# Kernel tuning notes

Hardware: AMD Instinct MI355X
Metric: run time of the kernel (lower is better)

## Reference

```python
"""Hybrid autoregressive decoder trunk: DEPTH post-norm (DeepNorm) layers.
Each layer, with alpha = (2*DEPTH)^(1/4):
  x <- LN1(alpha*x + 0.5*SwiGLU_1(x))                         (macaron half-step FFN)
  p  = x @ W_in   (one combined projection, columns partitioned among head groups)
  x <- LN2(alpha*x + concat[RWKV7(p_A), MultiScalePool(p_B), NSA(p_C)] @ W_out)
  x <- LN3(alpha*x + 0.5*SwiGLU_2(x))                         (macaron half-step FFN)
All token mixers are causal. Input x: (BATCH, SEQ, D_MODEL) float32.
Output: (BATCH, SEQ, D_MODEL).
"""
import numpy as np
import jax
import jax.numpy as jnp
from jax import lax

D_MODEL = 2048
BATCH = 4
SEQ = 4096
DEPTH = 4

F32 = jnp.float32
HEAD_DIM = 64
D_MIX = D_MODEL
D_RWKV = (3 * D_MIX) // 8
D_POOL = D_MIX // 4
D_NSA = D_MIX - D_RWKV - D_POOL
RW_HEADS = D_RWKV // HEAD_DIM
RW_DECAY_LORA = 64
RW_A_LORA = 64
RW_GATE_LORA = 128
RW_GN_EPS = 64e-5
RW_COLS = 3 * D_RWKV + RW_DECAY_LORA + RW_A_LORA + RW_GATE_LORA
RW_SPLITS = (D_RWKV, 2 * D_RWKV, 3 * D_RWKV, 3 * D_RWKV + RW_DECAY_LORA,
             3 * D_RWKV + RW_DECAY_LORA + RW_A_LORA)
POOL_WINDOWS = (2, 4, 8, 16)
POOL_GROUP = D_POOL // 4
NSA_HEADS = D_NSA // HEAD_DIM
NSA_KV_HEADS = 3
NSA_GQA = NSA_HEADS // NSA_KV_HEADS
NSA_KV = NSA_KV_HEADS * HEAD_DIM
NSA_COLS = D_NSA + 6 * NSA_KV + 3 * NSA_HEADS
NSA_SPLITS = (D_NSA, D_NSA + NSA_KV, D_NSA + 2 * NSA_KV, D_NSA + 3 * NSA_KV,
              D_NSA + 4 * NSA_KV, D_NSA + 5 * NSA_KV, D_NSA + 6 * NSA_KV)
CMP_BLOCK = 32
CMP_STRIDE = 16
CMP_HIDDEN = 256
SEL_BLOCK = 64
SEL_TOPK = 16
FORCE_SCORE = 1e9
WINDOW = 512
Q_BLOCK = 128
SEL_Q_CHUNK = 64
ROPE_THETA = 500000.0
ROPE_DIM = HEAD_DIM // 4
D_FF = ((8 * D_MODEL // 3 + 127) // 128) * 128
IN_COLS = RW_COLS + D_POOL + NSA_COLS
ALPHA = (2 * DEPTH) ** 0.25
BETA = (8 * DEPTH) ** -0.25
LN_EPS = 1e-5


def layer_norm(x, g, b):
    xf = x.astype(F32)
    mu = xf.mean(-1, keepdims=True)
    var = jnp.square(xf - mu).mean(-1, keepdims=True)
    return ((xf - mu) * lax.rsqrt(var + LN_EPS) * g + b).astype(x.dtype)


def swiglu(x, w_up, w_down):
    a, b = jnp.split(x @ w_up, 2, axis=-1)
    return (jax.nn.silu(a) * b) @ w_down


def token_shift(t):
    return jnp.pad(t[:, :-1], ((0, 0), (1, 0), (0, 0)))


def partial_rope(x, pos):
    half = ROPE_DIM // 2
    inv_freq = ROPE_THETA ** (-jnp.arange(half, dtype=F32) / half)
    ang = pos.astype(F32)[:, None] * inv_freq
    cos, sin = jnp.cos(ang)[:, None, :], jnp.sin(ang)[:, None, :]
    x1, x2, xp = x[..., :half], x[..., half:ROPE_DIM], x[..., ROPE_DIM:]
    rot = jnp.concatenate([x1 * cos - x2 * sin, x2 * cos + x1 * sin], axis=-1)
    return jnp.concatenate([rot.astype(x.dtype), xp], axis=-1)


def masked_softmax(s, mask):
    s = jnp.where(mask, s.astype(F32), -jnp.inf)
    m = jnp.max(s, axis=-1, keepdims=True)
    m = jnp.where(jnp.isfinite(m), m, 0.0)
    e = jnp.where(mask, jnp.exp(s - m), 0.0)
    return e / jnp.maximum(e.sum(-1, keepdims=True), jnp.finfo(F32).tiny)


def rwkv7_mix(p, mu, w0, w2, a0, a2, g2, k_k, k_a, r_k, gn_g, gn_b):
    """RWKV-7 time mixing. p: (B, S, RW_COLS) -> (B, S, D_RWKV)."""
    B, S, _ = p.shape
    dt = p.dtype
    p = p + (token_shift(p) - p) * mu
    r, k, v, wl, al, gl = jnp.split(p, RW_SPLITS, axis=-1)
    w = -jax.nn.softplus(-(w0 + jnp.tanh(wl) @ w2).astype(F32)) - 0.5
    decay = jnp.exp(-jnp.exp(w))
    a = jax.nn.sigmoid((a0 + al @ a2).astype(F32))
    g = jax.nn.sigmoid(gl) @ g2

    def heads(t):
        return t.astype(F32).reshape(B, S, RW_HEADS, HEAD_DIM)

    kk = heads(k * k_k)
    kk = kk / jnp.maximum(jnp.linalg.norm(kk, axis=-1, keepdims=True), 1e-12)
    k_mod = k.astype(F32) * (1.0 + (a - 1.0) * k_a)
    r_h, k_h, v_h, w_h, a_h = heads(r), heads(k_mod), heads(v), heads(decay), heads(a)

    def step(state, inp):
        r_t, w_t, k_t, v_t, kk_t, a_t = inp
        sa = jnp.einsum('bhvk,bhk->bhv', state, kk_t)
        state = (state * w_t[:, :, None, :]
                 - sa[..., None] * (kk_t * a_t)[:, :, None, :]
                 + v_t[..., :, None] * k_t[..., None, :])
        return state, jnp.einsum('bhvk,bhk->bhv', state, r_t)

    xs = tuple(jnp.moveaxis(t, 1, 0) for t in (r_h, w_h, k_h, v_h, kk, a_h))
    state0 = jnp.zeros((B, RW_HEADS, HEAD_DIM, HEAD_DIM), F32)
    _, y = lax.scan(step, state0, xs)
    y = jnp.moveaxis(y, 0, 1)
    ym = y.mean(-1, keepdims=True)
    yv = jnp.square(y - ym).mean(-1, keepdims=True)
    y = ((y - ym) * lax.rsqrt(yv + RW_GN_EPS)).reshape(B, S, D_RWKV) * gn_g + gn_b
    bonus = (jnp.sum(r_h * k_h * r_k, axis=-1, keepdims=True) * v_h).reshape(B, S, D_RWKV)
    return ((y + bonus) * g).astype(dt)


def pool_mix(p, pool_w, pool_b, pool_scale):
    """Causal multi-scale pooling. p: (B, S, D_POOL) -> (B, S, D_POOL)."""
    B, S, _ = p.shape
    n_g = len(POOL_WINDOWS)
    pf = p.astype(F32).reshape(B, S, n_g, POOL_GROUP)
    cs = jnp.cumsum(pf, axis=1)
    t1 = jnp.arange(1, S + 1, dtype=F32)
    pooled = []
    for gi, win in enumerate(POOL_WINDOWS):
        c = cs[:, :, gi]
        lagged = jnp.pad(c, ((0, 0), (win, 0), (0, 0)))[:, :S]
        count = jnp.minimum(t1, float(win))[None, :, None]
        pooled.append((c - lagged) / count - pf[:, :, gi])
    z = jnp.stack(pooled, axis=2)
    z = jnp.einsum('bsgc,gcd->bsgd', z, pool_w) + pool_b.reshape(n_g, POOL_GROUP)
    z = z * pool_scale.reshape(n_g, POOL_GROUP)
    return z.reshape(B, S, D_POOL).astype(p.dtype)


def compress(blocks, pe, w1, w2):
    h = jnp.einsum('bnlhd,ldf->bnhf', blocks + pe[:, None, :], w1)
    return jax.nn.gelu(h) @ w2


def nsa_mix(p, pos, cmp_pe_k, cmp_pe_v, cmp_k_w1, cmp_k_w2, cmp_v_w1, cmp_v_w2, gate_b):
    """Native sparse attention. p: (B, S, NSA_COLS) -> (B, S, D_NSA)."""
    B, S, _ = p.shape
    dt = p.dtype
    q, kc, vc, ks, vs, kw, vw, gl = jnp.split(p, NSA_SPLITS, axis=-1)
    kv_shape = (B, S, NSA_KV_HEADS, HEAD_DIM)
    q = partial_rope(q.reshape(B, S, NSA_HEADS, HEAD_DIM), pos)
    q = q.reshape(B, S, NSA_KV_HEADS, NSA_GQA, HEAD_DIM) * (HEAD_DIM ** -0.5)
    kc, vc, vs, vw = (t.reshape(kv_shape) for t in (kc, vc, vs, vw))
    ks = partial_rope(ks.reshape(kv_shape), pos)
    kw = partial_rope(kw.reshape(kv_shape), pos)
    gates = jax.nn.sigmoid((gl + gate_b).astype(F32)).reshape(B, S, NSA_KV_HEADS, NSA_GQA, 3)

    n_cmp = (S - CMP_BLOCK) // CMP_STRIDE + 1
    cmp_start = np.arange(n_cmp) * CMP_STRIDE
    cmp_idx = cmp_start[:, None] + np.arange(CMP_BLOCK)[None, :]
    cmp_end = cmp_start + CMP_BLOCK - 1
    k_cmp = compress(kc[:, cmp_idx], cmp_pe_k, cmp_k_w1, cmp_k_w2)
    v_cmp = compress(vc[:, cmp_idx], cmp_pe_v, cmp_v_w1, cmp_v_w2)
    k_cmp = partial_rope(k_cmp, jnp.asarray(cmp_end))
    s_cmp = jnp.einsum('bshgd,bnhd->bshgn', q, k_cmp)
    mask_cmp = (jnp.asarray(cmp_end)[None, :] <= pos[:, None])[None, :, None, None, :]
    p_cmp = masked_softmax(s_cmp, mask_cmp)
    o_cmp = jnp.einsum('bshgn,bnhd->bshgd', p_cmp.astype(dt), v_cmp)

    n_sel = S // SEL_BLOCK
    k_sel = min(SEL_TOPK, n_sel)
    sel_start = np.arange(n_sel) * SEL_BLOCK
    overlap = np.clip(np.minimum(cmp_start[:, None] + CMP_BLOCK, sel_start[None, :] + SEL_BLOCK)
                      - np.maximum(cmp_start[:, None], sel_start[None, :]), 0, None) / CMP_BLOCK
    imp = jnp.einsum('bshgn,nj->bshj', p_cmp, jnp.asarray(overlap, F32))
    blk = jnp.arange(n_sel)[None, :]
    cur = (pos // SEL_BLOCK)[:, None]
    forced = (blk == 0) | (blk == cur) | (blk == cur - 1)
    score = jnp.where(forced[None, :, None, :], FORCE_SCORE, imp)
    score = jnp.where((blk <= cur)[None, :, None, :], score, -jnp.inf)
    top_val, top_idx = lax.top_k(score, k_sel)
    top_ok = top_val > -jnp.inf
    ks_blk = ks.reshape(B, n_sel, SEL_BLOCK, NSA_KV_HEADS, HEAD_DIM).transpose(0, 3, 1, 2, 4)
    vs_blk = vs.reshape(B, n_sel, SEL_BLOCK, NSA_KV_HEADS, HEAD_DIM).transpose(0, 3, 1, 2, 4)
    nc = S // SEL_Q_CHUNK
    b_ix = jnp.arange(B)[:, None, None, None]
    h_ix = jnp.arange(NSA_KV_HEADS)[None, None, :, None]
    tok = jnp.arange(SEL_BLOCK)

    def chunk_first(t):
        return jnp.moveaxis(t.reshape(B, nc, SEL_Q_CHUNK, *t.shape[2:]), 1, 0)

    def sel_chunk(args):
        qc, idx, ok, qpos = args
        kg = ks_blk[b_ix, h_ix, idx]
        vg = vs_blk[b_ix, h_ix, idx]
        kpos = idx[..., None] * SEL_BLOCK + tok
        mask = ok[..., None] & (kpos <= qpos[None, :, None, None, None])
        s = jnp.einsum('bchgd,bchkld->bchgkl', qc, kg)
        pr = masked_softmax(s.reshape(*s.shape[:4], -1), mask.reshape(*mask.shape[:3], 1, -1))
        return jnp.einsum('bchgn,bchnd->bchgd', pr.astype(dt),
                          vg.reshape(*vg.shape[:3], -1, HEAD_DIM))

    o_sel = lax.map(sel_chunk, (chunk_first(q), chunk_first(top_idx), chunk_first(top_ok),
                                pos.reshape(nc, SEL_Q_CHUNK)))
    o_sel = jnp.moveaxis(o_sel, 0, 1).reshape(B, S, NSA_KV_HEADS, NSA_GQA, HEAD_DIM)

    n_qb = S // Q_BLOCK
    span = WINDOW + Q_BLOCK
    win_idx = np.arange(n_qb)[:, None] * Q_BLOCK + np.arange(span)[None, :]
    pad = ((0, 0), (WINDOW, 0), (0, 0), (0, 0))
    kb = jnp.pad(kw, pad)[:, win_idx]
    vb = jnp.pad(vw, pad)[:, win_idx]
    kpos = (win_idx - WINDOW)[:, None, :]
    qpos = np.arange(S).reshape(n_qb, Q_BLOCK)[:, :, None]
    mask_w = (kpos >= 0) & (kpos <= qpos) & (kpos > qpos - WINDOW)
    qb = q.reshape(B, n_qb, Q_BLOCK, NSA_KV_HEADS, NSA_GQA, HEAD_DIM)
    s_w = jnp.einsum('bnqhgd,bnkhd->bnhgqk', qb, kb)
    p_w = masked_softmax(s_w, jnp.asarray(mask_w)[None, :, None, None])
    o_win = jnp.einsum('bnhgqk,bnkhd->bnqhgd', p_w.astype(dt), vb)
    o_win = o_win.reshape(B, S, NSA_KV_HEADS, NSA_GQA, HEAD_DIM)

    o = gates[..., 0:1] * o_cmp + gates[..., 1:2] * o_sel + gates[..., 2:3] * o_win
    return o.reshape(B, S, D_NSA).astype(dt)


def setup_inputs(seed: int = 0) -> dict:
    key = jax.random.key(seed)
    keys = iter(jax.random.split(key, 48))
    L = DEPTH

    def nrm(shape, scale):
        return scale * jax.random.normal(next(keys), shape, F32)

    def unif(shape, lo, hi):
        return jax.random.uniform(next(keys), shape, F32, lo, hi)

    return {
        "x": nrm((BATCH, SEQ, D_MODEL), 1.0),
        "ffn1_w_up": nrm((L, D_MODEL, 2 * D_FF), D_MODEL ** -0.5),
        "ffn1_w_down": nrm((L, D_FF, D_MODEL), BETA * D_FF ** -0.5),
        "ln1_g": 1.0 + nrm((L, D_MODEL), 0.02),
        "ln1_b": nrm((L, D_MODEL), 0.02),
        "w_in": nrm((L, D_MODEL, IN_COLS), D_MODEL ** -0.5),
        "rw_mu": unif((L, RW_COLS), 0.0, 1.0),
        "rw_w0": unif((L, D_RWKV), -6.0, -1.0),
        "rw_w2": nrm((L, RW_DECAY_LORA, D_RWKV), RW_DECAY_LORA ** -0.5),
        "rw_a0": nrm((L, D_RWKV), 0.1),
        "rw_a2": nrm((L, RW_A_LORA, D_RWKV), RW_A_LORA ** -0.5),
        "rw_g2": nrm((L, RW_GATE_LORA, D_RWKV), RW_GATE_LORA ** -0.5),
        "rw_k_k": 0.85 + nrm((L, D_RWKV), 0.02),
        "rw_k_a": 1.0 + nrm((L, D_RWKV), 0.02),
        "rw_r_k": nrm((L, RW_HEADS, HEAD_DIM), 0.1),
        "rw_gn_g": 1.0 + nrm((L, D_RWKV), 0.02),
        "rw_gn_b": nrm((L, D_RWKV), 0.02),
        "pool_w": nrm((L, len(POOL_WINDOWS), POOL_GROUP, POOL_GROUP), POOL_GROUP ** -0.5),
        "pool_b": nrm((L, D_POOL), 0.02),
        "pool_scale": 1.0 + nrm((L, D_POOL), 0.1),
        "nsa_cmp_pe_k": nrm((L, CMP_BLOCK, HEAD_DIM), 0.02),
        "nsa_cmp_pe_v": nrm((L, CMP_BLOCK, HEAD_DIM), 0.02),
        "nsa_cmp_k_w1": nrm((L, CMP_BLOCK, HEAD_DIM, CMP_HIDDEN), (CMP_BLOCK * HEAD_DIM) ** -0.5),
        "nsa_cmp_k_w2": nrm((L, CMP_HIDDEN, HEAD_DIM), CMP_HIDDEN ** -0.5),
        "nsa_cmp_v_w1": nrm((L, CMP_BLOCK, HEAD_DIM, CMP_HIDDEN), (CMP_BLOCK * HEAD_DIM) ** -0.5),
        "nsa_cmp_v_w2": nrm((L, CMP_HIDDEN, HEAD_DIM), CMP_HIDDEN ** -0.5),
        "nsa_gate_b": nrm((L, 3 * NSA_HEADS), 0.1),
        "w_out": nrm((L, D_MIX, D_MODEL), BETA * D_MIX ** -0.5),
        "ln2_g": 1.0 + nrm((L, D_MODEL), 0.02),
        "ln2_b": nrm((L, D_MODEL), 0.02),
        "ffn2_w_up": nrm((L, D_MODEL, 2 * D_FF), D_MODEL ** -0.5),
        "ffn2_w_down": nrm((L, D_FF, D_MODEL), BETA * D_FF ** -0.5),
        "ln3_g": 1.0 + nrm((L, D_MODEL), 0.02),
        "ln3_b": nrm((L, D_MODEL), 0.02),
    }


def reference(x, ffn1_w_up, ffn1_w_down, ln1_g, ln1_b, w_in, rw_mu, rw_w0, rw_w2, rw_a0,
              rw_a2, rw_g2, rw_k_k, rw_k_a, rw_r_k, rw_gn_g, rw_gn_b, pool_w, pool_b,
              pool_scale, nsa_cmp_pe_k, nsa_cmp_pe_v, nsa_cmp_k_w1, nsa_cmp_k_w2,
              nsa_cmp_v_w1, nsa_cmp_v_w2, nsa_gate_b, w_out, ln2_g, ln2_b, ffn2_w_up,
              ffn2_w_down, ln3_g, ln3_b):
    pos = jnp.arange(x.shape[1])
    for l in range(DEPTH):
        x = layer_norm(ALPHA * x + 0.5 * swiglu(x, ffn1_w_up[l], ffn1_w_down[l]), ln1_g[l], ln1_b[l])
        p = x @ w_in[l]
        p_rw, p_pool, p_nsa = jnp.split(p, (RW_COLS, RW_COLS + D_POOL), axis=-1)
        y_rw = rwkv7_mix(p_rw, rw_mu[l], rw_w0[l], rw_w2[l], rw_a0[l], rw_a2[l], rw_g2[l],
                         rw_k_k[l], rw_k_a[l], rw_r_k[l], rw_gn_g[l], rw_gn_b[l])
        y_pool = pool_mix(p_pool, pool_w[l], pool_b[l], pool_scale[l])
        y_nsa = nsa_mix(p_nsa, pos, nsa_cmp_pe_k[l], nsa_cmp_pe_v[l], nsa_cmp_k_w1[l],
                        nsa_cmp_k_w2[l], nsa_cmp_v_w1[l], nsa_cmp_v_w2[l], nsa_gate_b[l])
        y = jnp.concatenate([y_rw, y_pool, y_nsa], axis=-1) @ w_out[l]
        x = layer_norm(ALPHA * x + y, ln2_g[l], ln2_b[l])
        x = layer_norm(ALPHA * x + 0.5 * swiglu(x, ffn2_w_up[l], ffn2_w_down[l]), ln3_g[l], ln3_b[l])
    return x
```

## Files before the change

### kernel.hip

```cpp
#include <hip/hip_runtime.h>
#include <cstdio>
#include <cstdint>
namespace pg8 {
#define PG8_LAS __attribute__((address_space(3)))
typedef unsigned short bf16_t;
typedef short bf16x8 __attribute__((ext_vector_type(8)));
typedef float f32x4 __attribute__((ext_vector_type(4)));
typedef unsigned u32x4 __attribute__((ext_vector_type(4)));
constexpr int BM = 256, BK = 64, HALF = 128, HTB = HALF * BK * 2  , STAGE_BYTES = 8 * HTB, NXCD = 8, WGM = 8;

__host__ __device__ __forceinline__ int lds_byte(int r, int c) { const int st = (r >> 4) * 2 + (c >> 5), rr = r & 15, cc = c & 31, ob = rr * 64 + cc * 2; return st * 1024 + (ob ^ (((ob >> 9) & 1) << 5)); }
__host__ __device__ __forceinline__ void stage_rc(int b, int& R, int& C) { const int st = b / 1024, sb = b % 1024, swz = sb ^ (((sb >> 9) & 1) << 5); R = (st >> 1) * 16 + swz / 64; C = (st & 1) * 32 + (swz % 64) / 2; }
__host__ __device__ __forceinline__ int perm32(int rho) { const int n = rho >> 4, i = rho & 15; return 8 * (i >> 2) + 4 * n + (i & 3); }

struct Unit { int pm, pn; };
struct Gemm { const bf16_t* A; const bf16_t* Bt; int M, N, K; };

struct StaticOrder {
    int nM, nN, nwg, G, c;
    __host__ __device__ void init(int M, int N, int G_, int c_) { nM = M / BM; nN = N / BM; nwg = nM * nN; G = G_; c = c_; }
    __host__ __device__ bool next(int i, Unit& u) const {
        const long L = (long)i * G + c; if (L >= nwg) return false;
        int wgid = (int)L; { const int q = nwg / NXCD, r = nwg % NXCD, xcd = wgid % NXCD, off = wgid / NXCD; wgid = (xcd < r ? xcd * (q + 1) : r * (q + 1) + (xcd - r) * q) + off; }
        const int nig = WGM * nN, gid = wgid / nig, fm = gid * WGM, gsz = (nM - fm) < WGM ? (nM - fm) : WGM;
        u.pm = fm + ((wgid % nig) % gsz); u.pn = (wgid % nig) / gsz; return true;
    }
    __device__ __forceinline__ void a_ready(const Unit&) const {}
    __device__ __forceinline__ void done(const Unit&) const {}
};

__device__ __forceinline__ unsigned cvt_pk_bf16(float lo, float hi) { unsigned r; asm volatile("v_cvt_pk_bf16_f32 %0, %1, %2" : "=v"(r) : "v"(lo), "v"(hi)); return r; }
typedef float f32x2 __attribute__((ext_vector_type(2)));
struct EpiSwiGLU {
    static constexpr bool PERM = true, AFTER_DRAIN = false;
    bf16_t* H; int ldh;
    __device__ __forceinline__ void operator()(const f32x4 (&acc)[2][2][4][2], const Unit& u, int wr, int wc, int fr, int fq) const {
        const int row0 = u.pm * BM + wr * 64 + fr, col0 = u.pn * HALF + wc * 32 + 8 * fq;
#pragma unroll
        for (int ai = 0; ai < 2; ++ai)
#pragma unroll
            for (int m = 0; m < 4; ++m) { bf16_t* rowp = H + (size_t)(row0 + ai * HALF + m * 16) * ldh + col0;
                float hv[8];
#pragma unroll
                for (int n = 0; n < 2; ++n)
#pragma unroll
                    for (int i = 0; i < 4; ++i) { const float a = acc[ai][0][m][n][i], b = acc[ai][1][m][n][i];
                        const float e = __builtin_amdgcn_exp2f(a * -1.44269504089f); hv[n * 4 + i] = a * __builtin_amdgcn_rcpf(1.0f + e) * b; }
                u32x4 w; w.x = cvt_pk_bf16(hv[0], hv[1]); w.y = cvt_pk_bf16(hv[2], hv[3]); w.z = cvt_pk_bf16(hv[4], hv[5]); w.w = cvt_pk_bf16(hv[6], hv[7]);
                *(u32x4*)rowp = w; }
    }
};
struct EpiResid {
    static constexpr bool PERM = false, AFTER_DRAIN = false;
    const float* X; float* Y; int ldc; float alpha, s;
    __device__ __forceinline__ void operator()(const f32x4 (&acc)[2][2][4][2], const Unit& u, int wr, int wc, int fr, int fq) const {
        const int row0 = u.pm * BM + wr * 64 + fr, col0 = u.pn * BM + wc * 32 + 4 * fq;
#pragma unroll
        for (int ai = 0; ai < 2; ++ai)
#pragma unroll
            for (int m = 0; m < 4; ++m) { const size_t off = (size_t)(row0 + ai * HALF + m * 16) * ldc + col0;
#pragma unroll
                for (int bj = 0; bj < 2; ++bj)
#pragma unroll
                    for (int n = 0; n < 2; ++n) { const f32x4 xv = *(const f32x4*)(X + off + bj * HALF + n * 16); *(f32x4*)(Y + off + bj * HALF + n * 16) = xv * alpha + acc[ai][bj][m][n] * s; }
                asm volatile("" ::: "memory"); }
    }
};
struct EpiF32 {
    static constexpr bool PERM = false, AFTER_DRAIN = false;
    float* C; int ldc;
    __device__ __forceinline__ void operator()(const f32x4 (&acc)[2][2][4][2], const Unit& u, int wr, int wc, int fr, int fq) const {
        const int row0 = u.pm * BM + wr * 64 + fr, col0 = u.pn * BM + wc * 32 + 4 * fq;
#pragma unroll
        for (int ai = 0; ai < 2; ++ai)
#pragma unroll
            for (int m = 0; m < 4; ++m) { float* rowp = C + (size_t)(row0 + ai * HALF + m * 16) * ldc + col0;
#pragma unroll
                for (int bj = 0; bj < 2; ++bj)
#pragma unroll
                    for (int n = 0; n < 2; ++n) *(f32x4*)(rowp + bj * HALF + n * 16) = acc[ai][bj][m][n]; }
    }
};

template <class Epi, class Sched, bool ALIGN_EPI = false, bool SP2 = false>
__device__ __forceinline__ void gemm_phase(PG8_LAS unsigned char* lds, const Gemm g, const Sched& S, const Epi& E) {
    int tid_ = threadIdx.x; asm volatile("" : "+v"(tid_));
    const int tid = tid_, wid = __builtin_amdgcn_readfirstlane(tid >> 6), lane = tid & 63, wr = wid >> 2, wc = wid & 3, fr = lane & 15, fq = lane >> 4;
    const int K = g.K, nt = K / BK;
    unsigned voffA[2], voffB[2];
#pragma unroll
    for (int i = 0; i < 2; ++i) { int R, C; stage_rc(tid * 16 + i * 8192, R, C); const int Rb = Epi::PERM ? ((R & ~31) + perm32(R & 31)) : R;
        voffA[i] = (unsigned)(R * K + C) * 2u; voffB[i] = (unsigned)(Rb * K + C) * 2u; }
    const size_t kstep = (size_t)(BK * 2);
    const size_t hstep = (size_t)HALF * K * 2;
    const size_t tstep = 2 * hstep;
    const unsigned ldsw = (unsigned)wid * 1024u;
    const int aoff = lds_byte(wr * 64 + fr, fq * 8), boff = lds_byte(wc * 32 + fr, fq * 8);
#define PG8_SA(b, h) (((b) * 2 + (h)) * HTB)
#define PG8_SB(b, h) ((4 + (b) * 2 + (h)) * HTB)
#define PG8_STAGE(bufoff, gbase, voff) do { _Pragma("unroll") for (int _i = 0; _i < 2; ++_i) \
        __builtin_amdgcn_global_load_lds((const unsigned*)((const char*)(gbase) + (voff)[_i]), (PG8_LAS unsigned*)(lds + (bufoff) + ldsw + _i * 8192), 16, 0, 0); } while (0)
#define PG8_LDA(dst, b, h) do { _Pragma("unroll") for (int m = 0; m < 4; ++m) _Pragma("unroll") for (int k = 0; k < 2; ++k) dst[m][k] = *(const PG8_LAS bf16x8*)(lds + PG8_SA(b, h) + aoff + m * 2048 + k * 1024); } while (0)
#define PG8_LDB(dst, b, h) do { _Pragma("unroll") for (int n = 0; n < 2; ++n) _Pragma("unroll") for (int k = 0; k < 2; ++k) dst[n][k] = *(const PG8_LAS bf16x8*)(lds + PG8_SB(b, h) + boff + n * 2048 + k * 1024); } while (0)
#define PG8_MMA(ai, bj, At, Bt) do { __builtin_amdgcn_s_setprio(1); _Pragma("unroll") for (int m = 0; m < 4; ++m) _Pragma("unroll") for (int n = 0; n < 2; ++n) _Pragma("unroll") for (int k = 0; k < 2; ++k) \
        acc[ai][bj][m][n] = __builtin_amdgcn_mfma_f32_16x16x32_bf16(Bt[n][k], At[m][k], acc[ai][bj][m][n], 0, 0, 0); __builtin_amdgcn_s_setprio(0); } while (0)
#define PG8_WAIT_V(n) asm volatile("s_waitcnt vmcnt(" #n ")" ::: "memory")
#define PG8_WAIT_L(n) asm volatile("s_waitcnt lgkmcnt(" #n ")" ::: "memory")
#define PG8_BAR __builtin_amdgcn_s_barrier()
#define PG8_SCHED __builtin_amdgcn_sched_barrier(0)
    Unit cur, nxt; int ui = 0;
    if (!S.next(0, cur)) return;
    f32x4 acc[2][2][4][2];
#pragma unroll
    for (int a = 0; a < 2; ++a)
#pragma unroll
        for (int b = 0; b < 2; ++b)
#pragma unroll
            for (int m = 0; m < 4; ++m)
#pragma unroll
                for (int n = 0; n < 2; ++n) acc[a][b][m][n] = (f32x4){0.f, 0.f, 0.f, 0.f};
    bf16x8 At[4][2], B0[2][2], B1[2][2];
    const char* cA = (const char*)g.A + (size_t)cur.pm * tstep; const char* cB = (const char*)g.Bt + (size_t)cur.pn * tstep;
    S.a_ready(cur);
    if constexpr (SP2) {
        PG8_STAGE(PG8_SB(0, 0), cB, voffB); PG8_STAGE(PG8_SB(0, 1), cB + hstep, voffB); PG8_STAGE(PG8_SA(0, 0), cA, voffA); PG8_STAGE(PG8_SA(0, 1), cA + hstep, voffA);
        if (wr == 1) PG8_BAR;
        PG8_WAIT_V(2); PG8_BAR;
        PG8_STAGE(PG8_SB(1, 0), cB + kstep, voffB); PG8_STAGE(PG8_SA(1, 0), cA + kstep, voffA); PG8_STAGE(PG8_SB(1, 1), cB + hstep + kstep, voffB);
        PG8_WAIT_V(6); PG8_BAR;
    } else {
        PG8_STAGE(PG8_SB(0, 0), cB, voffB); PG8_STAGE(PG8_SA(0, 0), cA, voffA); PG8_STAGE(PG8_SB(0, 1), cB + hstep, voffB); PG8_STAGE(PG8_SA(0, 1), cA + hstep, voffA);
        if (wr == 1) PG8_BAR;
        PG8_WAIT_V(4); PG8_BAR;
        PG8_STAGE(PG8_SB(1, 0), cB + kstep, voffB); PG8_STAGE(PG8_SA(1, 0), cA + kstep, voffA); PG8_STAGE(PG8_SB(1, 1), cB + hstep + kstep, voffB);
        PG8_WAIT_V(6); PG8_BAR;
    }
    for (;;) {
        const bool has_next = S.next(ui + 1, nxt);
        const char* nA = has_next ? (const char*)g.A + (size_t)nxt.pm * tstep : cA; const char* nB = has_next ? (const char*)g.Bt + (size_t)nxt.pn * tstep : cB;
        for (int t = 0; t < nt; t += 2) {
            const bool last = (t == nt - 2);
            const char* a1 = cA + (size_t)(t + 1) * kstep;
            const char* a2 = last ? nA : cA + (size_t)(t + 2) * kstep; const char* b2 = last ? nB : cB + (size_t)(t + 2) * kstep;
            const char* a3 = a2 + kstep; const char* b3 = b2 + kstep;
            if (last && has_next) S.a_ready(nxt);
            if constexpr (SP2) {
            PG8_LDB(B0, 0, 0); PG8_LDB(B1, 0, 1); PG8_SCHED; PG8_LDA(At, 0, 0); PG8_STAGE(PG8_SA(1, 1), a1 + hstep, voffA);
            PG8_WAIT_V(8); PG8_WAIT_L(0); PG8_BAR; PG8_MMA(0, 0, At, B0); PG8_MMA(0, 1, At, B1); PG8_BAR; PG8_SCHED;
            PG8_LDA(At, 0, 1); PG8_STAGE(PG8_SB(0, 0), b2, voffB); PG8_STAGE(PG8_SB(0, 1), b2 + hstep, voffB); PG8_STAGE(PG8_SA(0, 0), a2, voffA);
            PG8_WAIT_V(8); PG8_WAIT_L(0); PG8_BAR; PG8_MMA(1, 0, At, B0); PG8_MMA(1, 1, At, B1); PG8_BAR; PG8_SCHED;
            PG8_LDB(B0, 1, 0); PG8_LDB(B1, 1, 1); PG8_SCHED; PG8_LDA(At, 1, 0); PG8_STAGE(PG8_SA(0, 1), a2 + hstep, voffA);
            PG8_WAIT_V(8); PG8_WAIT_L(0); PG8_BAR; PG8_MMA(0, 0, At, B0); PG8_MMA(0, 1, At, B1); PG8_BAR; PG8_SCHED;
            PG8_LDA(At, 1, 1); PG8_STAGE(PG8_SB(1, 0), b3, voffB); PG8_STAGE(PG8_SB(1, 1), b3 + hstep, voffB); PG8_STAGE(PG8_SA(1, 0), a3, voffA);
            PG8_WAIT_V(8); PG8_WAIT_L(0); PG8_BAR; PG8_MMA(1, 0, At, B0); PG8_MMA(1, 1, At, B1); PG8_BAR; PG8_SCHED;
            } else {
            PG8_LDB(B0, 0, 0); PG8_SCHED; PG8_LDA(At, 0, 0); PG8_STAGE(PG8_SA(1, 1), a1 + hstep, voffA);
            PG8_WAIT_L(8); PG8_BAR; PG8_WAIT_L(0); PG8_MMA(0, 0, At, B0); PG8_BAR; PG8_SCHED;
            PG8_LDB(B1, 0, 1); PG8_STAGE(PG8_SB(0, 0), b2, voffB);
            PG8_BAR; PG8_WAIT_L(0); PG8_MMA(0, 1, At, B1); PG8_BAR;
            PG8_LDA(At, 0, 1); PG8_STAGE(PG8_SA(0, 0), a2, voffA);
            PG8_BAR; PG8_WAIT_L(0); PG8_MMA(1, 0, At, B0); PG8_BAR; PG8_SCHED;
            PG8_STAGE(PG8_SB(0, 1), b2 + hstep, voffB);
            PG8_WAIT_V(6); PG8_BAR; PG8_MMA(1, 1, At, B1); PG8_BAR;
            PG8_LDB(B0, 1, 0); PG8_SCHED; PG8_LDA(At, 1, 0); PG8_STAGE(PG8_SA(0, 1), a2 + hstep, voffA);
            PG8_WAIT_L(8); PG8_BAR; PG8_WAIT_L(0); PG8_MMA(0, 0, At, B0); PG8_BAR; PG8_SCHED;
            PG8_LDB(B1, 1, 1); PG8_STAGE(PG8_SB(1, 0), b3, voffB);
            PG8_BAR; PG8_WAIT_L(0); PG8_MMA(0, 1, At, B1); PG8_BAR;
            PG8_LDA(At, 1, 1); PG8_STAGE(PG8_SA(1, 0), a3, voffA);
            PG8_BAR; PG8_WAIT_L(0); PG8_MMA(1, 0, At, B0); PG8_BAR; PG8_SCHED;
            PG8_STAGE(PG8_SB(1, 1), b3 + hstep, voffB);
            PG8_WAIT_V(6); PG8_BAR; PG8_MMA(1, 1, At, B1); PG8_BAR;
            }
        }
        if constexpr (ALIGN_EPI) { if (wr == 0) PG8_BAR; }
        if constexpr (!Epi::AFTER_DRAIN) { E(acc, cur, wr, wc, fr, fq); S.done(cur); }
        if (!has_next) break;
#pragma unroll
        for (int a = 0; a < 2; ++a)
#pragma unroll
            for (int b = 0; b < 2; ++b)
#pragma unroll
                for (int m = 0; m < 4; ++m)
#pragma unroll
                    for (int n = 0; n < 2; ++n) acc[a][b][m][n] = (f32x4){0.f, 0.f, 0.f, 0.f};
        cur = nxt; cA = nA; cB = nB; ++ui;
        if constexpr (ALIGN_EPI) { if (wr == 1) PG8_BAR; }
    }
    PG8_WAIT_V(0);
    if constexpr (!ALIGN_EPI) { if (wr == 0) PG8_BAR; }
    PG8_BAR;
    if constexpr (Epi::AFTER_DRAIN) { E.fused(acc, cur, wr, wc, fr, fq, lds, wid, lane); S.done(cur); }
#undef PG8_SA
#undef PG8_SB
#undef PG8_STAGE
#undef PG8_LDA
#undef PG8_LDB
#undef PG8_MMA
#undef PG8_WAIT_V
#undef PG8_WAIT_L
#undef PG8_BAR
#undef PG8_SCHED
}
}

constexpr int NWAVES = 8, NTHR = 512;
constexpr int NB = 4, SEQ = 4096, DM = 2048, MTOK = NB * SEQ, NLAYER = 4;
constexpr int DFF = 5504, NUP = 2 * DFF;
constexpr int INC = 5028, INP = 5120;
constexpr int DRW = 768, RWC = 2560, PO_POOL = 2560, DPOOL = 512, PO_NSA = 3072;
constexpr int PO_Q = PO_NSA, PO_KC = PO_NSA + 768, PO_VC = PO_KC + 192, PO_KS = PO_VC + 192, PO_VS = PO_KS + 192, PO_KW = PO_VS + 192, PO_VW = PO_KW + 192, PO_GL = PO_VW + 192;
static_assert(PO_GL + 36 == INC, "W_in column map");
constexpr int NCMP = 255, NCMPP = 256;
constexpr float ALPHA = 1.6817928305074290f;
constexpr float LN_EPS = 1e-5f, GN_EPS = 64e-5f;
constexpr int NPH = 1 + 14 * NLAYER;

constexpr size_t MiB = 1u << 20;
constexpr size_t WS_CTL = 0, CTL_ZERO_BYTES = 1 * MiB;
constexpr size_t WS_ROPE = 1 * MiB;
constexpr size_t WS_KC = 2 * MiB, WS_VC = 2 * MiB + 512 * 1024;
constexpr size_t WS_SC = 3 * MiB;
constexpr size_t WS_WUP1 = 8 * MiB, WS_WDN1 = 51 * MiB, WS_WIN = WS_WDN1 + 21 * MiB + 512 * 1024, WS_WOUT = WS_WIN + 20 * MiB, WS_WUP2 = WS_WOUT + 8 * MiB, WS_WDN2 = WS_WUP2 + 43 * MiB;
constexpr size_t WS_XB = 165 * MiB;
static_assert(WS_WDN2 + (size_t)DM * DFF * 2 <= WS_XB, "weights map");
constexpr size_t WS_CAT = 229 * MiB;
constexpr size_t WS_QR = 293 * MiB;
constexpr size_t WS_KS = 317 * MiB, WS_KW = 323 * MiB, WS_VS = 329 * MiB, WS_VW = 335 * MiB;
constexpr size_t WS_P = 341 * MiB;
constexpr size_t WS_H = 661 * MiB;
constexpr size_t WS_Y = 833 * MiB;
constexpr size_t WS_SV = WS_H;
constexpr size_t SV_STRIDE = 48 * MiB;
static_assert(WS_SV + 6 * SV_STRIDE <= WS_Y + 128 * MiB, "scan overlay");
constexpr size_t WS_G = 961 * MiB, WS_YS = 1009 * MiB;
constexpr size_t WS_VST = 1057 * MiB, WS_VWT = 1063 * MiB;
constexpr size_t WS_VCT = 6 * MiB;
constexpr size_t WS_SW = 1069 * MiB;
constexpr size_t WS_W2T = WS_SW, WS_A2T = WS_W2T + 768 * 64 * 2, WS_G2T = WS_A2T + 768 * 64 * 2, WS_PWT = WS_G2T + 768 * 128 * 2;
constexpr size_t WS_W1T = WS_PWT + 4 * 128 * 128 * 2, WS_W2CT = WS_W1T + 2 * 256 * 2048 * 2, WS_CBIAS = WS_W2CT + 2 * 64 * 256 * 2;
constexpr size_t WS_SPREC = 1073 * MiB;
constexpr size_t SPREC_BYTES = 15360, WS_END = WS_SPREC + (size_t)NB * 12 * 256 * SPREC_BYTES + MiB;
static_assert(WS_CBIAS + 2 * 256 * 4 <= WS_END, "small weights map");

constexpr int LDS_SCRATCH = 147456;
constexpr int LDS_BYTES = LDS_SCRATCH + 1024, MISC_OFF = LDS_SCRATCH + 320;

#define GAS __attribute__((address_space(1)))
#define LAS __attribute__((address_space(3)))
typedef unsigned short bf16;
typedef float f32x4 __attribute__((ext_vector_type(4)));
typedef float f32x2 __attribute__((ext_vector_type(2)));
typedef unsigned u32x4 __attribute__((ext_vector_type(4)));
typedef unsigned u32x2 __attribute__((ext_vector_type(2)));
#define LDS_WAIT() asm volatile("s_waitcnt lgkmcnt(0)" ::: "memory")
__device__ __forceinline__ unsigned f2bf(float f) { unsigned u = __builtin_bit_cast(unsigned, f); return (u + 0x7fffu + ((u >> 16) & 1u)) >> 16; }
__device__ __forceinline__ unsigned pk2(float lo, float hi) { return f2bf(lo) | (f2bf(hi) << 16); }
__device__ __forceinline__ float bf2f(unsigned short b) { return __builtin_bit_cast(float, ((unsigned)b) << 16); }
__device__ __forceinline__ float wave_sum(float v) {
#pragma unroll
    for (int o = 1; o < 64; o <<= 1) v += __shfl_xor(v, o);
    return v;
}
__device__ __forceinline__ float wave_max(float v) {
#pragma unroll
    for (int o = 1; o < 64; o <<= 1) v = fmaxf(v, __shfl_xor(v, o));
    return v;
}
__device__ __forceinline__ float sigmoidf_(float x) { return 1.0f / (1.0f + expf(-x)); }
template <int CTRL> __device__ __forceinline__ float dpp_f(float v) { return __builtin_bit_cast(float, __builtin_amdgcn_update_dpp(0, __builtin_bit_cast(int, v), CTRL, 0xF, 0xF, true)); }
__device__ __forceinline__ float row16_sum(float v) {
    v += dpp_f<0xB1>(v); v += dpp_f<0x4E>(v); v += dpp_f<0x141>(v); v += dpp_f<0x140>(v); return v;
}

#define XB_TMO      128
#define XB_XCNT(j)  (256  + 64 * (j))
#define XB_XSUB(j)  (1280 + 64 * (j))
#define XB_XGEN(j)  (2304 + 64 * (j))
#define XB_TOP      3328
#define XB_TOPGEN   3392
#define XCD_BAR_WORDS 3456
#define XB_SPIN_CAP (1u << 18)

__device__ __forceinline__ unsigned xb_ld(unsigned* p)              { return __hip_atomic_load(p, __ATOMIC_RELAXED, __HIP_MEMORY_SCOPE_AGENT); }
__device__ __forceinline__ unsigned xb_add(unsigned* p, unsigned v) { return __hip_atomic_fetch_add(p, v, __ATOMIC_RELAXED, __HIP_MEMORY_SCOPE_AGENT); }
__device__ __forceinline__ unsigned xb_xcc_id() { return (unsigned)__builtin_amdgcn_s_getreg((3 << 11) | 20) & 0xFu; }
#define XB_SPIN(cond, bar) do { unsigned _sp = 0; while (cond) { __builtin_amdgcn_s_sleep(1); \
    if ((++_sp & 255u) == 0u) { if (xb_ld(&(bar)[XB_TMO])) break; if (_sp > XB_SPIN_CAP) { atomicAdd(&(bar)[XB_TMO], 1u); break; } } } } while (0)

struct XcdBarrier {
    unsigned* bar; unsigned x;
    volatile LAS unsigned* st;
};

__device__ __forceinline__ XcdBarrier xcd_barrier_post(unsigned* bar, volatile LAS unsigned* st) {
    XcdBarrier b; b.bar = bar; b.x = xb_xcc_id(); b.st = st;
    if (threadIdx.x == 0) (void)xb_add(&bar[XB_XCNT(b.x)], 1u);
    return b;
}
__device__ __forceinline__ void xcd_barrier_complete(unsigned* bar, unsigned x, unsigned& nloc, unsigned& nx) {
    const unsigned G = gridDim.x * gridDim.y * gridDim.z;
    unsigned sum, cnt, mine, sp = 0u;
    for (;;) {
        sum = 0u; cnt = 0u; mine = 0u;
#pragma unroll
        for (unsigned j = 0; j < 16; ++j) { const unsigned c = xb_ld(&bar[XB_XCNT(j)]); sum += c; cnt += (c > 0u) ? 1u : 0u; mine = (j == x) ? c : mine; }
        if (sum == G) break;
        __builtin_amdgcn_s_sleep(1);
        if ((++sp & 255u) == 0u) { if (xb_ld(&bar[XB_TMO])) break; if (sp > XB_SPIN_CAP) { atomicAdd(&bar[XB_TMO], 1u); break; } }
    }
    nloc = mine > 0u ? mine : 1u; nx = cnt > 0u ? cnt : 1u;
}

__device__ __forceinline__ void xcd_barrier(const XcdBarrier& b) {
    asm volatile("s_waitcnt vmcnt(0)" ::: "memory");
    __syncthreads();
    if (threadIdx.x == 0) {
        unsigned* bar = b.bar;
        __builtin_amdgcn_s_waitcnt(0);
        unsigned nloc = b.st[0], nx = b.st[1];
        if (nloc == 0u) { xcd_barrier_complete(bar, b.x, nloc, nx); b.st[0] = nloc; b.st[1] = nx; }
        const unsigned old = xb_add(&bar[XB_XSUB(b.x)], 1u);
        const unsigned gen = old / nloc;
        if (old + 1u == (gen + 1u) * nloc) {
            __builtin_amdgcn_fence(__ATOMIC_RELEASE, "agent");
            asm volatile("s_waitcnt vmcnt(0)" ::: "memory");
            const unsigned og = xb_add(&bar[XB_TOP], 1u);
            const unsigned tg = og / nx;
            if (og + 1u == (tg + 1u) * nx) xb_add(&bar[XB_TOPGEN], 1u);
            else XB_SPIN(xb_ld(&bar[XB_TOPGEN]) == tg, bar);
            __builtin_amdgcn_fence(__ATOMIC_ACQUIRE, "agent");
            xb_add(&bar[XB_XGEN(b.x)], 1u);
            asm volatile("s_waitcnt vmcnt(0)" ::: "memory");
        } else {
            XB_SPIN(xb_ld(&bar[XB_XGEN(b.x)]) == gen, bar);
            __builtin_amdgcn_fence(__ATOMIC_ACQUIRE, "agent");
            asm volatile("s_waitcnt vmcnt(0)" ::: "memory");
        }
    }
    __syncthreads();
}

struct Args { const float* in[34]; float* out; unsigned char* ws; int ph_lo, ph_hi; };
__device__ __forceinline__ int opaque0() { int z = 0; asm volatile("" : "+s"(z)); return z; }
#define OPQ_S(x) asm volatile("" : "+s"(x))
#define OPQ_SI(x) do { (x) = __builtin_amdgcn_readfirstlane(x); asm volatile("" : "+s"(x)); } while (0)
#define OPQ_V(x) asm volatile("" : "+v"(x))
#define INPTR(a, idx) ((a).in[(idx) + opaque0()])
enum { I_X = 0, I_UP1, I_DN1, I_LN1G, I_LN1B, I_WIN, I_MU, I_W0, I_W2, I_A0, I_A2, I_G2, I_KK, I_KA, I_RK, I_GNG, I_GNB, I_PW, I_PB, I_PS, I_PEK, I_PEV, I_CK1, I_CK2, I_CV1, I_CV2, I_GB, I_WOUT, I_LN2G, I_LN2B, I_UP2, I_DN2, I_LN3G, I_LN3B };

__device__ __forceinline__ void transpose_item(const float* W, int K, int Nsrc, bf16* WT, int dst0, LAS float* scr, int k0, int n0, int lane) {
    const int n = n0 + (lane & 31); const bool ok = n < Nsrc;
#pragma unroll 8
    for (int i = 0; i < 32; ++i) { const int kk = 2 * i + (lane >> 5); scr[kk * 33 + (lane & 31)] = ok ? W[(size_t)(k0 + kk) * Nsrc + n] : 0.f; }
    LDS_WAIT();
    const int c = lane & 7;
#pragma unroll
    for (int j = 0; j < 4; ++j) { const int nn = (lane >> 3) + 8 * j; const LAS float* s = scr + (8 * c) * 33 + nn;
        u32x4 o; o.x = pk2(s[0 * 33], s[1 * 33]); o.y = pk2(s[2 * 33], s[3 * 33]); o.z = pk2(s[4 * 33], s[5 * 33]); o.w = pk2(s[6 * 33], s[7 * 33]);
        *(u32x4*)(WT + (size_t)(dst0 + nn) * K + k0 + 8 * c) = o; }
    LDS_WAIT();
}
__device__ __forceinline__ int up_dst_row(int n0) { return n0 < DFF ? 256 * (n0 / 128) + (n0 % 128) : 256 * ((n0 - DFF) / 128) + 128 + ((n0 - DFF) % 128); }

__device__ __forceinline__ void phase_wconv(const Args& a, int l, LAS unsigned char* lds, int gw, int NGW, int wave, int lane) {
    OPQ_SI(gw); OPQ_SI(wave); OPQ_V(lane);
    LAS float* scr = (LAS float*)(lds + wave * 16384);
    unsigned char* ws = a.ws + opaque0();
    constexpr int I_UP = (DM / 64) * (NUP / 32), I_DN = (DFF / 64) * (DM / 32), I_IN = (DM / 64) * (INP / 32), I_OUT = (DM / 64) * (DM / 32);
    constexpr int NIT = 2 * I_UP + 2 * I_DN + I_IN + I_OUT + 24 + 24 + 48 + 32 + 512 + 16;
    for (int it = gw; it < NIT; it += NGW) {
        int r = it;
        if (r < 2 * I_UP) { const int which = r / I_UP; r -= which * I_UP; const int nblk = NUP / 32, kb = r / nblk, nb = r % nblk;
            const float* W = a.in[which ? I_UP2 : I_UP1] + (size_t)l * DM * NUP; bf16* WT = (bf16*)(ws + (which ? WS_WUP2 : WS_WUP1));
            transpose_item(W, DM, NUP, WT, up_dst_row(32 * nb), scr, 64 * kb, 32 * nb, lane); continue; }
        r -= 2 * I_UP;
        if (r < 2 * I_DN) { const int which = r / I_DN; r -= which * I_DN; const int nblk = DM / 32, kb = r / nblk, nb = r % nblk;
            const float* W = a.in[which ? I_DN2 : I_DN1] + (size_t)l * DFF * DM; bf16* WT = (bf16*)(ws + (which ? WS_WDN2 : WS_WDN1));
            transpose_item(W, DFF, DM, WT, 32 * nb, scr, 64 * kb, 32 * nb, lane); continue; }
        r -= 2 * I_DN;
        if (r < I_IN) { const int nblk = INP / 32, kb = r / nblk, nb = r % nblk;
            transpose_item(INPTR(a, I_WIN) + (size_t)l * DM * INC, DM, INC, (bf16*)(ws + WS_WIN), 32 * nb, scr, 64 * kb, 32 * nb, lane); continue; }
        r -= I_IN;
        if (r < I_OUT) { const int nblk = DM / 32, kb = r / nblk, nb = r % nblk;
            transpose_item(INPTR(a, I_WOUT) + (size_t)l * DM * DM, DM, DM, (bf16*)(ws + WS_WOUT), 32 * nb, scr, 64 * kb, 32 * nb, lane); continue; }
        r -= I_OUT;
        if (r < 24) { transpose_item(INPTR(a, I_W2) + (size_t)l * 64 * DRW, 64, DRW, (bf16*)(ws + WS_W2T), 32 * r, scr, 0, 32 * r, lane); continue; } r -= 24;
        if (r < 24) { transpose_item(INPTR(a, I_A2) + (size_t)l * 64 * DRW, 64, DRW, (bf16*)(ws + WS_A2T), 32 * r, scr, 0, 32 * r, lane); continue; } r -= 24;
        if (r < 48) { const int kb = r / 24, nb = r % 24; transpose_item(INPTR(a, I_G2) + (size_t)l * 128 * DRW, 128, DRW, (bf16*)(ws + WS_G2T), 32 * nb, scr, 64 * kb, 32 * nb, lane); continue; } r -= 48;
        if (r < 32) { const int gi = r >> 3, q = r & 7, kb = q >> 2, nb = q & 3; transpose_item(INPTR(a, I_PW) + ((size_t)l * 4 + gi) * 128 * 128, 128, 128, (bf16*)(ws + WS_PWT) + gi * 128 * 128, 32 * nb, scr, 64 * kb, 32 * nb, lane); continue; } r -= 32;
        if (r < 512) { const int ten = r >> 8, q = r & 255, kb = q >> 3, nb = q & 7; transpose_item(INPTR(a, ten ? I_CV1 : I_CK1) + (size_t)l * 2048 * 256, 2048, 256, (bf16*)(ws + WS_W1T) + (size_t)ten * 256 * 2048, 32 * nb, scr, 64 * kb, 32 * nb, lane); continue; } r -= 512;
        { const int ten = r >> 3, q = r & 7, kb = q >> 1, nb = q & 1; transpose_item(INPTR(a, ten ? I_CV2 : I_CK2) + (size_t)l * 256 * 64, 256, 64, (bf16*)(ws + WS_W2CT) + (size_t)ten * 64 * 256, 32 * nb, scr, 64 * kb, 32 * nb, lane); }
    }
    if (gw / NWAVES == NGW / NWAVES - 1) { const int tid2 = wave * 64 + lane, ten = tid2 >> 8, f = tid2 & 255;
        const float* pe = INPTR(a, ten ? I_PEV : I_PEK) + (size_t)l * 2048; const float* w1 = INPTR(a, ten ? I_CV1 : I_CK1) + (size_t)l * 2048 * 256 + f; float acc = 0.f;
        for (int k = 0; k < 2048; ++k) acc = fmaf(pe[k], w1[(size_t)k * 256], acc);
        ((float*)(ws + WS_CBIAS))[ten * 256 + f] = acc; }
}

__device__ __forceinline__ void phase_prologue(const Args& a, int gtid, int NGT) {
    OPQ_V(gtid);
    const f32x4* x4 = (const f32x4*)INPTR(a, I_X); u32x2* xb = (u32x2*)(a.ws + WS_XB);
    for (size_t i = gtid; i < (size_t)MTOK * DM / 4; i += NGT) { const f32x4 v = x4[i]; u32x2 o; o.x = pk2(v.x, v.y); o.y = pk2(v.z, v.w); xb[i] = o; }
    f32x2* rope = (f32x2*)(a.ws + WS_ROPE);
    for (int i = gtid; i < SEQ * 8; i += NGT) { const int s = i >> 3, k = i & 7;
        const float inv = powf(500000.0f, -(float)k * 0.125f); const float ang = (float)s * inv;
        const double ad = (double)ang; const double q = __builtin_rint(ad * 0.15915494309189535); const double rr = ad - q * 6.283185307179586;
        const float rf = (float)rr; rope[i] = (f32x2){cosf(rf), sinf(rf)}; }
}

__device__ __forceinline__ void phase_ln(const float* Y, const float* g, const float* b, float* X, bf16* XB, int gw, int NGW, int lane) {
    OPQ_SI(gw); OPQ_V(lane);
    f32x4 gv[8], bv[8];
#pragma unroll
    for (int j = 0; j < 8; ++j) { gv[j] = ((const f32x4*)g)[64 * j + lane]; bv[j] = ((const f32x4*)b)[64 * j + lane]; }
    for (int m = gw; m < MTOK; m += NGW) {
        const f32x4* yr = (const f32x4*)(Y + (size_t)m * DM) + lane; f32x4 v[8]; float s = 0.f;
#pragma unroll
        for (int j = 0; j < 8; ++j) { v[j] = yr[64 * j]; s += (v[j].x + v[j].y) + (v[j].z + v[j].w); }
        const float mean = wave_sum(s) * (1.f / DM); float s2 = 0.f;
#pragma unroll
        for (int j = 0; j < 8; ++j) { v[j] = v[j] - mean; s2 += (v[j].x * v[j].x + v[j].y * v[j].y) + (v[j].z * v[j].z + v[j].w * v[j].w); }
        const float rstd = 1.f / sqrtf(wave_sum(s2) * (1.f / DM) + LN_EPS);
        f32x4* xr = (f32x4*)(X + (size_t)m * DM) + lane; u32x2* xb = (u32x2*)(XB + (size_t)m * DM) + lane;
#pragma unroll
        for (int j = 0; j < 8; ++j) { const f32x4 o = v[j] * rstd * gv[j] + bv[j]; xr[64 * j] = o; u32x2 w; w.x = pk2(o.x, o.y); w.y = pk2(o.z, o.w); xb[64 * j] = w; }
    }
}


typedef float f32x16 __attribute__((ext_vector_type(16)));
typedef short bf16x8 __attribute__((ext_vector_type(8)));
#define MFMA32(a, b, c) __builtin_amdgcn_mfma_f32_32x32x16_bf16((a), (b), (c), 0, 0, 0)
#define WSYNC() asm volatile("s_waitcnt lgkmcnt(0)" ::: "memory")
__device__ __forceinline__ void half_swap(float x, float& lo, float& hi) { float a = x, b = x; asm volatile("s_nop 1\n\tv_permlane32_swap_b32 %0, %1" : "+v"(a), "+v"(b)); lo = a; hi = b; }
__device__ __forceinline__ float half_max(float x) { float lo, hi; half_swap(x, lo, hi); return fmaxf(lo, hi); }
__device__ __forceinline__ float half_sum(float x) { float lo, hi; half_swap(x, lo, hi); return lo + hi; }
__device__ __forceinline__ float other_half(float x, int h) { float lo, hi; half_swap(x, lo, hi); return h ? lo : hi; }
__device__ __forceinline__ unsigned cvtpk(float lo, float hi) { unsigned r; asm volatile("v_cvt_pk_bf16_f32 %0, %1, %2" : "=v"(r) : "v"(lo), "v"(hi)); return r; }
__device__ __forceinline__ float half32_sum(float v) { v = row16_sum(v); float a = v, b = v; asm volatile("s_nop 1\n\tv_permlane16_swap_b32 %0, %1" : "+v"(a), "+v"(b)); return a + b; }
__device__ __forceinline__ int vt_pos(int k) { return 16 * ((k >> 2) & 1) + 8 * (k >> 4) + 4 * ((k >> 3) & 1) + (k & 3); }

#ifndef M1_PREFETCH
#define M1_PREFETCH 1
#endif
constexpr int XP = 264, ZP = 520, HP = 264;
__device__ __forceinline__ bf16x8 lds_frag(const LAS bf16* p) { return *(const LAS bf16x8*)p; }
__device__ __forceinline__ bf16x8 cvt8(const f32x4 a, const f32x4 b) { u32x4 w; w.x = cvtpk(a.x, a.y); w.y = cvtpk(a.z, a.w); w.z = cvtpk(b.x, b.y); w.w = cvtpk(b.z, b.w); return __builtin_bit_cast(bf16x8, w); }
__device__ __forceinline__ void phase_m1(const Args& a, int l, LAS unsigned char* lds, int bid, int G, int tid, int wave, int lane) {
    OPQ_SI(bid); OPQ_V(tid); OPQ_SI(wave); lane = tid & 63;
    unsigned char* ws = a.ws + opaque0(); const float* P = (const float*)(ws + WS_P);
    const int r = lane & 31, h = lane >> 5;
    const f32x2* rope = (const f32x2*)(ws + WS_ROPE);
    for (int unit = bid; unit < MTOK / 64; unit += G) {
        const int t0 = unit * 64, b = t0 >> 12, s0 = t0 & (SEQ - 1);
        LAS bf16* XL = (LAS bf16*)lds;
        LAS bf16* ZL = (LAS bf16*)(lds + 64 * XP * 2);
        { const float* mu = INPTR(a, I_MU) + (size_t)l * RWC;
            for (int i = tid; i < 64 * 256; i += NTHR) { const int tt = i >> 8, j = i & 255, col = 2304 + j; const int m = t0 + tt;
                const float pc = P[(size_t)m * INP + col]; const float pp = (s0 + tt) > 0 ? P[(size_t)(m - 1) * INP + col] : 0.f; const float v = pc + (pp - pc) * mu[col];
                const float f = j < 64 ? tanhf(v) : (j < 128 ? v : sigmoidf_(v)); XL[tt * XP + j] = (bf16)f2bf(f); }
            {
                const int ch = tid, gi = ch >> 7, win = 2 << gi; const float* pp = P + (size_t)t0 * INP + PO_POOL + ch; float sum = 0.f;
                for (int j = 1; j < win; ++j) if (s0 - j >= 0) sum += pp[-(ptrdiff_t)j * INP];
#pragma unroll 8
                for (int tt = 0; tt < 64; ++tt) { const int s = s0 + tt; const float cur = pp[(size_t)tt * INP]; sum += cur; const int cnt = (s + 1) < win ? (s + 1) : win;
                    ZL[tt * ZP + ch] = (bf16)f2bf(sum / (float)cnt - cur); if (s - win + 1 >= 0) sum -= pp[((ptrdiff_t)tt - win + 1) * INP]; } } }
        __syncthreads();
        {
            const float* mu = INPTR(a, I_MU) + (size_t)l * RWC; const float* w0 = INPTR(a, I_W0) + (size_t)l * DRW; const float* a0 = INPTR(a, I_A0) + (size_t)l * DRW;
            const float* k_k = INPTR(a, I_KK) + (size_t)l * DRW; const float* k_a = INPTR(a, I_KA) + (size_t)l * DRW; const float* r_k = INPTR(a, I_RK) + (size_t)l * DRW;
            const bf16* W2T = (const bf16*)(ws + WS_W2T); const bf16* A2T = (const bf16*)(ws + WS_A2T); const bf16* G2T = (const bf16*)(ws + WS_G2T);
            float* vKK = (float*)(ws + WS_SV); float* vWR = (float*)(ws + WS_SV + SV_STRIDE); float* vW = (float*)(ws + WS_SV + 2 * SV_STRIDE);
            float* vKM = (float*)(ws + WS_SV + 3 * SV_STRIDE); float* vBB = (float*)(ws + WS_SV + 4 * SV_STRIDE); float* vV = (float*)(ws + WS_SV + 5 * SV_STRIDE);
            float* vG = (float*)(ws + WS_G); float* SC = (float*)(ws + WS_SC);
#pragma unroll 1
            for (int jj = 0; jj < 3; ++jj) {
                const int job = wave + 8 * jj, hd = job >> 1, th = job & 1;
                f32x16 aU[2], aA[2];
#pragma unroll
                for (int t = 0; t < 2; ++t)
#pragma unroll
                    for (int i = 0; i < 16; ++i) { aU[t][i] = 0.f; aA[t][i] = 0.f; }
                const LAS bf16* xa = XL + (32 * th + r) * XP + 8 * h;
#pragma unroll
                for (int ks = 0; ks < 4; ++ks) { const bf16x8 xt = lds_frag(xa + 16 * ks), xl = lds_frag(xa + 64 + 16 * ks);
#pragma unroll
                    for (int t = 0; t < 2; ++t) { const int c = hd * 64 + 32 * t + r;
                        aU[t] = MFMA32(xt, *(const bf16x8*)(W2T + (size_t)c * 64 + 16 * ks + 8 * h), aU[t]);
                        aA[t] = MFMA32(xl, *(const bf16x8*)(A2T + (size_t)c * 64 + 16 * ks + 8 * h), aA[t]); } }
                float pmr[2], pmk[2], pmv[2], pw0[2], pa0[2], pkk[2], pka[2], prk[2];
#pragma unroll
                for (int t = 0; t < 2; ++t) { const int c = hd * 64 + 32 * t + r; pmr[t] = mu[c]; pmk[t] = mu[768 + c]; pmv[t] = mu[1536 + c]; pw0[t] = w0[c]; pa0[t] = a0[c]; pkk[t] = k_k[c]; pka[t] = k_a[c]; prk[t] = r_k[c]; }
                const int lo_p = 4 * h * INP + hd * 64 + r, lo_s = 4 * h * DRW + hd * 64 + r;
                float ld[2][12];
#define M1_LOADROW(buf, i) do { int mr_ = t0 + 32 * th + ((i) & 3) + 8 * ((i) >> 2); OPQ_SI(mr_); const bool first_ = (s0 + 32 * th + ((i) & 3) + 8 * ((i) >> 2) + 4 * h) == 0; \
        const float* pc_ = P + (size_t)mr_ * INP; const float* pp_ = pc_ - INP; _Pragma("unroll") for (int t = 0; t < 2; ++t) { const int o = lo_p + 32 * t; \
        buf[6 * t + 0] = pc_[o]; buf[6 * t + 1] = pc_[o + 768]; buf[6 * t + 2] = pc_[o + 1536]; buf[6 * t + 3] = first_ ? 0.f : pp_[o]; buf[6 * t + 4] = first_ ? 0.f : pp_[o + 768]; buf[6 * t + 5] = first_ ? 0.f : pp_[o + 1536]; } } while (0)
                M1_LOADROW(ld[0], 0);
#pragma unroll
                for (int i = 0; i < 16; ++i) {
#if M1_PREFETCH
                    if (i + 1 < 16) M1_LOADROW(ld[(i + 1) & 1], i + 1);
#else
                    if (i > 0) M1_LOADROW(ld[i & 1], i);
#endif
                    int mrow = t0 + 32 * th + (i & 3) + 8 * (i >> 2); OPQ_SI(mrow);
                    float rr[2], kv[2], vv[2], dec[2], av[2], kr[2], km[2];
                    float ss = 0.f, s1 = 0.f, s2 = 0.f, s3 = 0.f;
#pragma unroll
                    for (int t = 0; t < 2; ++t) { const float* L = ld[i & 1] + 6 * t;
                        const float rc = L[0], kc = L[1], vc = L[2], rp = L[3], kp = L[4], vp = L[5];
                        rr[t] = rc + (rp - rc) * pmr[t]; kv[t] = kc + (kp - kc) * pmk[t]; vv[t] = vc + (vp - vc) * pmv[t];
                        const float uu = pw0[t] + aU[t][i]; const float z = -uu; const float sp = z > 20.f ? z : log1pf(expf(z)); dec[t] = expf(-expf(-sp - 0.5f));
                        av[t] = sigmoidf_(pa0[t] + aA[t][i]);
                        kr[t] = kv[t] * pkk[t]; km[t] = kv[t] * (1.0f + (av[t] - 1.0f) * pka[t]);
                        ss += kr[t] * kr[t]; s1 += kr[t] * av[t] * rr[t]; s2 += km[t] * rr[t]; s3 += rr[t] * km[t] * prk[t]; }
                    ss = half32_sum(ss); s1 = half32_sum(s1); s2 = half32_sum(s2); s3 = half32_sum(s3);
                    const float invn = 1.0f / fmaxf(sqrtf(ss), 1e-12f);
                    const size_t ro = (size_t)mrow * DRW;
#pragma unroll
                    for (int t = 0; t < 2; ++t) { const int o = lo_s + 32 * t; const float kk = kr[t] * invn;
                        (vKK + ro)[o] = kk; (vWR + ro)[o] = dec[t] * rr[t]; (vW + ro)[o] = dec[t]; (vKM + ro)[o] = km[t]; (vBB + ro)[o] = kk * av[t]; (vV + ro)[o] = vv[t]; }
                    if (r == 0) *(f32x4*)(SC + ((size_t)mrow * 12 + hd) * 4 + 4 * h * 48) = (f32x4){s1 * invn, s2, s3, 0.f};
                    asm volatile("" ::: "memory");
                }
#undef M1_LOADROW
                { f32x16 aG[2];
#pragma unroll
                    for (int t = 0; t < 2; ++t)
#pragma unroll
                        for (int i = 0; i < 16; ++i) aG[t][i] = 0.f;
#pragma unroll
                    for (int ks = 0; ks < 8; ++ks) { const bf16x8 xg = lds_frag(xa + 128 + 16 * ks);
#pragma unroll
                        for (int t = 0; t < 2; ++t) { const int c = hd * 64 + 32 * t + r; aG[t] = MFMA32(xg, *(const bf16x8*)(G2T + (size_t)c * 128 + 16 * ks + 8 * h), aG[t]); } }
#pragma unroll
                    for (int i = 0; i < 16; ++i) { int mrow = t0 + 32 * th + (i & 3) + 8 * (i >> 2); OPQ_SI(mrow); float* gp = vG + (size_t)mrow * DRW;
#pragma unroll
                        for (int t = 0; t < 2; ++t) gp[lo_s + 32 * t] = aG[t][i]; } }
            }
        }
        {
            int lane_b = lane; OPQ_V(lane_b); const int r = lane_b & 31, h = lane_b >> 5;
            const int gi = wave >> 1, th = wave & 1; const bf16* PWT = (const bf16*)(ws + WS_PWT) + gi * 128 * 128;
            const float* pb = INPTR(a, I_PB) + (size_t)l * DPOOL + gi * 128; const float* psc = INPTR(a, I_PS) + (size_t)l * DPOOL + gi * 128; bf16* CAT = (bf16*)(ws + WS_CAT);
            f32x16 acc[4];
#pragma unroll
            for (int t = 0; t < 4; ++t)
#pragma unroll
                for (int i = 0; i < 16; ++i) acc[t][i] = 0.f;
            const LAS bf16* za = ZL + (32 * th + r) * ZP + gi * 128 + 8 * h;
#pragma unroll
            for (int ks = 0; ks < 8; ++ks) { const bf16x8 zf = lds_frag(za + 16 * ks);
#pragma unroll
                for (int t = 0; t < 4; ++t) acc[t] = MFMA32(zf, *(const bf16x8*)(PWT + (size_t)(32 * t + r) * 128 + 16 * ks + 8 * h), acc[t]); }
#pragma unroll
            for (int t = 0; t < 4; ++t) { const int d = 32 * t + r; const float bv = pb[d], sv = psc[d];
#pragma unroll
                for (int i = 0; i < 16; ++i) { const int m = t0 + 32 * th + (i & 3) + 8 * (i >> 2) + 4 * h; CAT[(size_t)m * DM + DRW + gi * 128 + d] = (bf16)f2bf((acc[t][i] + bv) * sv); } }
        }
        __syncthreads();
        {
            int tid_c = tid; OPQ_V(tid_c); const int tid = tid_c;
            bf16* QR = (bf16*)(ws + WS_QR); bf16* KS = (bf16*)(ws + WS_KS); bf16* KW = (bf16*)(ws + WS_KW); bf16* VST = (bf16*)(ws + WS_VST); bf16* VWT = (bf16*)(ws + WS_VWT);
            LAS float* T0 = (LAS float*)lds; LAS float* T1 = T0 + 64 * 193;
            for (int i = tid; i < 64 * 1152; i += NTHR) { const int tt = i / 1152, c = i - tt * 1152; const int m = t0 + tt, s = s0 + tt; const float* pr = P + (size_t)m * INP;
                int src; bf16* dst; float scale = 1.f;
                if (c < 768) { src = PO_Q + c; dst = QR + (size_t)m * 768 + c; scale = 0.125f * 1.4426950408889634f; }
                else if (c < 960) { const int cc = c - 768; src = PO_KS + cc; dst = KS + (((size_t)(b * 3 + (cc >> 6)) * 128 + (s >> 5)) * 32 + (s & 31)) * 64 + (cc & 63); }
                else { const int cc = c - 960; src = PO_KW + cc; dst = KW + (((size_t)(b * 3 + (cc >> 6)) * 128 + (s >> 5)) * 32 + (s & 31)) * 64 + (cc & 63); }
                const int d = c & 63; float v = pr[src];
                if (d < 16) { const f32x2 cs = rope[s * 8 + (d & 7)]; v = d < 8 ? v * cs.x - pr[src + 8] * cs.y : v * cs.x + pr[src - 8] * cs.y; }
                *dst = (bf16)f2bf(v * scale); }
            for (int i = tid; i < 64 * 384; i += NTHR) { const int tt = i / 384, c = i - tt * 384; const float* pr = P + (size_t)(t0 + tt) * INP;
                if (c < 192) T0[tt * 193 + c] = pr[PO_VS + c]; else T1[tt * 193 + (c - 192)] = pr[PO_VW + (c - 192)]; }
            __syncthreads();
            for (int i = tid; i < 384 * 64; i += NTHR) { const int c2 = i >> 6, tok = i & 63; const int which = c2 >= 192, c = which ? c2 - 192 : c2;
                const float v = (which ? T1 : T0)[tok * 193 + c]; const int sk = s0 + tok;
                bf16* dst = (which ? VWT : VST) + (((size_t)(b * 3 + (c >> 6)) * 128 + (sk >> 5)) * 64 + (c & 63)) * 32 + vt_pos(sk & 31); *dst = (bf16)f2bf(v); }
        }
        __syncthreads();
    }
    {
        int lane_d = lane; OPQ_V(lane_d); const int r = lane_d & 31, h = lane_d >> 5;
        LAS bf16* HL = (LAS bf16*)lds;
        const float* cbias = (const float*)(ws + WS_CBIAS); bf16* KC = (bf16*)(ws + WS_KC); bf16* VCT = (bf16*)(ws + WS_VCT);
        for (int u = bid; u < 2 * NB * 3 * 8; u += G) {
            const int ten = u / 96, q = u - ten * 96, b = q / 24, q2 = q - b * 24, hh = q2 >> 3, nt = q2 & 7, n0 = 32 * nt;
            const bf16* W1T = (const bf16*)(ws + WS_W1T) + (size_t)ten * 256 * 2048 + (size_t)(32 * wave + r) * 2048 + 8 * h;
            const int tk0 = 16 * (n0 + r);
            const float* pa = P + ((size_t)b * SEQ + tk0) * INP + (ten ? PO_VC : PO_KC) + hh * 64 + 8 * h;
            f32x16 acc;
#pragma unroll
            for (int i = 0; i < 16; ++i) acc[i] = 0.f;
            f32x4 xa[2][8]; bf16x8 wb[2][4];
#define CMP_LOAD(sl, ll) do { const bool ok_ = tk0 + (ll) < SEQ; const float* pl_ = pa + (size_t)(ll) * INP; _Pragma("unroll") for (int ds = 0; ds < 4; ++ds) { \
        xa[sl][2 * ds] = ok_ ? *(const f32x4*)(pl_ + 16 * ds) : (f32x4){0.f, 0.f, 0.f, 0.f}; xa[sl][2 * ds + 1] = ok_ ? *(const f32x4*)(pl_ + 16 * ds + 4) : (f32x4){0.f, 0.f, 0.f, 0.f}; \
        wb[sl][ds] = *(const bf16x8*)(W1T + 64 * (ll) + 16 * ds); } } while (0)
            CMP_LOAD(0, 0);
#pragma unroll 1
            for (int ll = 0; ll < 32; ll += 2) {
                CMP_LOAD(1, ll + 1);
#pragma unroll
                for (int ds = 0; ds < 4; ++ds) acc = MFMA32(cvt8(xa[0][2 * ds], xa[0][2 * ds + 1]), wb[0][ds], acc);
                if (ll + 2 < 32) CMP_LOAD(0, ll + 2);
#pragma unroll
                for (int ds = 0; ds < 4; ++ds) acc = MFMA32(cvt8(xa[1][2 * ds], xa[1][2 * ds + 1]), wb[1][ds], acc);
            }
#undef CMP_LOAD
            { const float cb = cbias[ten * 256 + 32 * wave + r];
#pragma unroll
                for (int i = 0; i < 16; ++i) { const float x = acc[i] + cb; const float gl = 0.5f * x * (1.0f + tanhf(0.7978845608028654f * (x + 0.044715f * x * x * x)));
                    HL[((i & 3) + 8 * (i >> 2) + 4 * h) * HP + 32 * wave + r] = (bf16)f2bf(gl); } }
            __syncthreads();
            if (wave < 2) {
                const bf16* W2CT = (const bf16*)(ws + WS_W2CT) + (size_t)ten * 64 * 256 + (size_t)(32 * wave + r) * 256 + 8 * h;
                f32x16 o;
#pragma unroll
                for (int i = 0; i < 16; ++i) o[i] = 0.f;
                const LAS bf16* ha = HL + r * HP + 8 * h;
#pragma unroll
                for (int ks = 0; ks < 16; ++ks) o = MFMA32(lds_frag(ha + 16 * ks), *(const bf16x8*)(W2CT + 16 * ks), o);
                const int d = 32 * wave + r;
#pragma unroll
                for (int i = 0; i < 16; ++i) { const int n = n0 + (i & 3) + 8 * (i >> 2) + 4 * h; float v = o[i];
                    if (ten == 0) { const float other = dpp_f<0x128>(v);
                        if (wave == 0 && r < 16) { const f32x2 cs = rope[((16 * n + 31) & (SEQ - 1)) * 8 + (r & 7)]; v = r < 8 ? v * cs.x - other * cs.y : v * cs.x + other * cs.y; }
                        if (n < NCMP) KC[((size_t)(b * 3 + hh) * NCMPP + n) * 64 + d] = (bf16)f2bf(v); }
                    else if (n < NCMP) VCT[(((size_t)(b * 3 + hh) * 8 + (n >> 5)) * 64 + d) * 32 + vt_pos(n & 31)] = (bf16)f2bf(v); }
            }
            __syncthreads();
        }
    }
}

constexpr int SPX = 72;
__device__ __forceinline__ void phase_scan_prep(const Args& a, LAS unsigned char* lds, int gw, int NGW, int wave, int lane) {
    OPQ_SI(gw); OPQ_SI(wave); OPQ_V(lane);
    unsigned char* ws = a.ws + opaque0();
    LAS unsigned char* wl = lds + wave * 16384;
    LAS bf16* XA = (LAS bf16*)wl; LAS bf16* XR = XA + 16 * SPX; LAS bf16* XB_ = XR + 16 * SPX; LAS bf16* XK = XB_ + 16 * SPX;
    LAS float* GB = (LAS float*)(wl + 4 * 16 * SPX * 2); LAS float* GK = GB + 256; LAS float* HB = GK + 256; LAS float* HK = HB + 256; LAS float* NM = HK + 256;
    const int r = lane & 31, h = lane >> 5;
    const GAS float* vKK = (const GAS float*)(ws + WS_SV); const GAS float* vWR = (const GAS float*)(ws + WS_SV + SV_STRIDE); const GAS float* vW = (const GAS float*)(ws + WS_SV + 2 * SV_STRIDE);
    const GAS float* vKM = (const GAS float*)(ws + WS_SV + 3 * SV_STRIDE); const GAS float* vBB = (const GAS float*)(ws + WS_SV + 4 * SV_STRIDE); const GAS float* vV = (const GAS float*)(ws + WS_SV + 5 * SV_STRIDE);
#pragma unroll 1
    for (int item = gw; item < NB * 12 * 256; item += NGW) {
        const int hd = item >> 8, c = item & 255, b = hd / 12, hh = hd - b * 12;
        const size_t o0 = ((size_t)b * SEQ + 16 * c) * DRW + hh * 64 + lane;
        GAS unsigned char* rec = (GAS unsigned char*)(ws + WS_SPREC) + (size_t)item * SPREC_BYTES;
        float al[16], rh[16], be[16], ka[16], vv[16]; float g = 1.f;
#pragma unroll
        for (int t = 0; t < 16; ++t) { const size_t o = o0 + (size_t)t * DRW; const float w = vW[o], kk = vKK[o], bb = vBB[o], km = vKM[o], wr = vWR[o]; vv[t] = vV[o];
            al[t] = g * kk; rh[t] = g * wr; g *= w; const float ig = 1.0f / g; be[t] = bb * ig; ka[t] = km * ig; }
#pragma unroll
        for (int t = 0; t < 16; ++t) { XA[t * SPX + lane] = (bf16)f2bf(al[t]); XR[t * SPX + lane] = (bf16)f2bf(rh[t]); XB_[t * SPX + lane] = (bf16)f2bf(be[t]); XK[t * SPX + lane] = (bf16)f2bf(ka[t]); }
#pragma unroll
        for (int hp = 0; hp < 2; ++hp) {
            u32x4 wb, wk, wv;
            wb.x = cvtpk(be[4 * hp + 0], be[4 * hp + 1]); wb.y = cvtpk(be[4 * hp + 2], be[4 * hp + 3]); wb.z = cvtpk(be[8 + 4 * hp + 0], be[8 + 4 * hp + 1]); wb.w = cvtpk(be[8 + 4 * hp + 2], be[8 + 4 * hp + 3]);
            wk.x = cvtpk(ka[4 * hp + 0], ka[4 * hp + 1]); wk.y = cvtpk(ka[4 * hp + 2], ka[4 * hp + 3]); wk.z = cvtpk(ka[8 + 4 * hp + 0], ka[8 + 4 * hp + 1]); wk.w = cvtpk(ka[8 + 4 * hp + 2], ka[8 + 4 * hp + 3]);
            wv.x = cvtpk(vv[4 * hp + 0], vv[4 * hp + 1]); wv.y = cvtpk(vv[4 * hp + 2], vv[4 * hp + 3]); wv.z = cvtpk(vv[8 + 4 * hp + 0], vv[8 + 4 * hp + 1]); wv.w = cvtpk(vv[8 + 4 * hp + 2], vv[8 + 4 * hp + 3]);
            *(GAS u32x4*)(rec + 4096 + ((h * 2 + hp) * 32 + r) * 16) = wb; *(GAS u32x4*)(rec + 6144 + ((h * 2 + hp) * 32 + r) * 16) = wk;
            *(GAS u32x4*)(rec + 9216 + h * 3072 + 2048 + (hp * 32 + r) * 16) = wv; }
        *(GAS float*)(rec + 8704 + ((h * 2 + ((r >> 2) & 1)) * 16 + (r & 3) + 4 * (r >> 3)) * 4) = g;
        WSYNC();
        const bool lo16 = r < 16; const bf16x8 zf = {0, 0, 0, 0, 0, 0, 0, 0};
#define SP_GRAM(X1, X2, OUT, INCL) do { f32x16 D; _Pragma("unroll") for (int i = 0; i < 16; ++i) D[i] = 0.f; \
            _Pragma("unroll") for (int ks = 0; ks < 4; ++ks) { const bf16x8 fa = lo16 ? *(const LAS bf16x8*)(X1 + r * SPX + 16 * ks + 8 * h) : zf, fb = lo16 ? *(const LAS bf16x8*)(X2 + r * SPX + 16 * ks + 8 * h) : zf; D = MFMA32(fa, fb, D); } \
            if (lo16) { _Pragma("unroll") for (int i = 0; i < 8; ++i) { const int t = (i & 3) + 8 * (i >> 2) + 4 * h; OUT[t * 16 + r] = (INCL ? r <= t : r < t) ? D[i] : 0.f; } } } while (0)
        SP_GRAM(XA, XB_, GB, false); SP_GRAM(XA, XK, GK, false); SP_GRAM(XR, XB_, HB, true); SP_GRAM(XR, XK, HK, true);
#undef SP_GRAM
        WSYNC();
        { const int cc = lane & 15; float n[16];
#pragma unroll
            for (int t = 0; t < 16; ++t) { float acc = t == cc ? 1.f : 0.f;
#pragma unroll
                for (int s2 = 0; s2 < t; ++s2) acc -= GB[t * 16 + s2] * n[s2];
                n[t] = acc; }
            if (lane < 16) {
#pragma unroll
                for (int t = 0; t < 16; ++t) NM[t * 16 + cc] = n[t]; } }
        if (lo16) { u32x4 w_; const LAS float* hr = HB + r * 16 + 4 * h;
            w_.x = cvtpk(hr[0], hr[1]); w_.y = cvtpk(hr[2], hr[3]); w_.z = cvtpk(hr[8], hr[9]); w_.w = cvtpk(hr[10], hr[11]); *(GAS u32x4*)(rec + 8192 + (h * 16 + r) * 16) = w_; }
        WSYNC();
        { float ap[16];
#pragma unroll
            for (int t = 0; t < 16; ++t) { float acc = 0.f;
#pragma unroll
                for (int s2 = 0; s2 <= t; ++s2) acc = fmaf(NM[t * 16 + s2], al[s2], acc);
                ap[t] = acc; }
#pragma unroll
            for (int t = 0; t < 16; ++t) XA[t * SPX + lane] = (bf16)f2bf(ap[t]); }
        WSYNC();
        if (lo16) {
#pragma unroll
            for (int ks = 0; ks < 4; ++ks) { const LAS bf16* pa = XA + r * SPX + 16 * ks + 4 * h; const LAS bf16* pr = XR + r * SPX + 16 * ks + 4 * h;
                const u32x2 a0 = *(const LAS u32x2*)pa, a1 = *(const LAS u32x2*)(pa + 8), r0 = *(const LAS u32x2*)pr, r1 = *(const LAS u32x2*)(pr + 8);
                *(GAS u32x4*)(rec + ((ks * 2 + h) * 16 + r) * 16) = (u32x4){a0.x, a0.y, a1.x, a1.y}; *(GAS u32x4*)(rec + 2048 + ((ks * 2 + h) * 16 + r) * 16) = (u32x4){r0.x, r0.y, r1.x, r1.y}; } }
        { float wq[16], p1[16], yk[16];
#pragma unroll
            for (int t = 0; t < 16; ++t) { float acc = 0.f, acy = 0.f;
#pragma unroll
                for (int s2 = 0; s2 <= t; ++s2) { if (s2 < t) acc = fmaf(GK[t * 16 + s2], vv[s2], acc); acy = fmaf(HK[t * 16 + s2], vv[s2], acy); }
                wq[t] = acc; yk[t] = acy; }
#pragma unroll
            for (int t = 0; t < 16; ++t) { float acc = 0.f;
#pragma unroll
                for (int s2 = 0; s2 <= t; ++s2) acc = fmaf(NM[t * 16 + s2], wq[s2], acc);
                p1[t] = acc; }
            GAS unsigned char* rv = rec + 9216 + h * 3072;
#pragma unroll
            for (int hq = 0; hq < 2; ++hq) { u32x4 wp, wy;
                wp.x = cvtpk(p1[4 * hq + 0], p1[4 * hq + 1]); wp.y = cvtpk(p1[4 * hq + 2], p1[4 * hq + 3]); wp.z = cvtpk(p1[8 + 4 * hq + 0], p1[8 + 4 * hq + 1]); wp.w = cvtpk(p1[8 + 4 * hq + 2], p1[8 + 4 * hq + 3]);
                wy.x = cvtpk(yk[4 * hq + 0], yk[4 * hq + 1]); wy.y = cvtpk(yk[4 * hq + 2], yk[4 * hq + 3]); wy.z = cvtpk(yk[8 + 4 * hq + 0], yk[8 + 4 * hq + 1]); wy.w = cvtpk(yk[8 + 4 * hq + 2], yk[8 + 4 * hq + 3]);
                *(GAS u32x4*)(rv + (hq * 32 + r) * 16) = wp; *(GAS u32x4*)(rv + 1024 + (hq * 32 + r) * 16) = wy; } }
        WSYNC();
    }
}
__device__ __forceinline__ void scan_seq(const Args& a, LAS unsigned char* lds, int grp, int lane) {
    OPQ_SI(grp); OPQ_V(lane);
    __builtin_amdgcn_s_setprio(3);
    unsigned char* ws = a.ws + opaque0();
    const int hd = grp % 48, vt = grp / 48, b = hd / 12, hh = hd - b * 12;
    const int r = lane & 31, h = lane >> 5; const bool lo16 = r < 16;
    LAS unsigned char* RS = lds + 16384;
    const GAS unsigned char* recs = (const GAS unsigned char*)(ws + WS_SPREC) + (size_t)hd * 256 * SPREC_BYTES;
    GAS float* yp = (GAS float*)(ws + WS_YS) + (size_t)b * SEQ * DRW + hh * 64 + 32 * vt + r;
    const bf16x8 zf = {0, 0, 0, 0, 0, 0, 0, 0};
    f32x16 T0, T1;
#pragma unroll
    for (int i = 0; i < 16; ++i) { T0[i] = 0.f; T1[i] = 0.f; }
#define SQ_DMA(slot, ck) do { const GAS unsigned char* rp_ = recs + (size_t)(ck) * SPREC_BYTES + lane * 16; LAS unsigned char* ls_ = RS + (slot) * 12288; \
        _Pragma("unroll") for (int q = 0; q < 9; ++q) __builtin_amdgcn_global_load_lds((const unsigned*)(rp_ + 1024 * q), (LAS unsigned*)(ls_ + 1024 * q), 16, 0, 0); \
        _Pragma("unroll") for (int q = 0; q < 3; ++q) __builtin_amdgcn_global_load_lds((const unsigned*)(rp_ + 9216 + 3072 * vt + 1024 * q), (LAS unsigned*)(ls_ + 9216 + 1024 * q), 16, 0, 0); } while (0)
    SQ_DMA(0, 0); SQ_DMA(1, 1);
#pragma unroll 1
    for (int ck = 0; ck < 256; ++ck) {
        const LAS unsigned char* L = RS + (ck & 1) * 12288;
        if (ck == 0) asm volatile("s_waitcnt vmcnt(12)" ::: "memory"); else if (ck + 1 < 256) asm volatile("s_waitcnt vmcnt(20)" ::: "memory"); else asm volatile("s_waitcnt vmcnt(0)" ::: "memory");
        bf16x8 tb[4];
#pragma unroll
        for (int s2 = 0; s2 < 2; ++s2) { u32x4 w0, w1;
            w0.x = cvtpk(T0[8 * s2], T0[8 * s2 + 1]); w0.y = cvtpk(T0[8 * s2 + 2], T0[8 * s2 + 3]); w0.z = cvtpk(T0[8 * s2 + 4], T0[8 * s2 + 5]); w0.w = cvtpk(T0[8 * s2 + 6], T0[8 * s2 + 7]);
            w1.x = cvtpk(T1[8 * s2], T1[8 * s2 + 1]); w1.y = cvtpk(T1[8 * s2 + 2], T1[8 * s2 + 3]); w1.z = cvtpk(T1[8 * s2 + 4], T1[8 * s2 + 5]); w1.w = cvtpk(T1[8 * s2 + 6], T1[8 * s2 + 7]);
            tb[s2] = __builtin_bit_cast(bf16x8, w0); tb[2 + s2] = __builtin_bit_cast(bf16x8, w1); }
        f32x16 aU, aY;
#pragma unroll
        for (int i = 0; i < 16; ++i) { aU[i] = 0.f; aY[i] = 0.f; }
        { const u32x4 yk = *(const LAS u32x4*)(L + 9216 + 1024 + lane * 16);
            aY[0] = __builtin_bit_cast(float, yk.x << 16); aY[1] = __builtin_bit_cast(float, yk.x & 0xffff0000u); aY[2] = __builtin_bit_cast(float, yk.y << 16); aY[3] = __builtin_bit_cast(float, yk.y & 0xffff0000u);
            aY[4] = __builtin_bit_cast(float, yk.z << 16); aY[5] = __builtin_bit_cast(float, yk.z & 0xffff0000u); aY[6] = __builtin_bit_cast(float, yk.w << 16); aY[7] = __builtin_bit_cast(float, yk.w & 0xffff0000u); }
#pragma unroll
        for (int ks = 0; ks < 4; ++ks) { const bf16x8 fa = lo16 ? *(const LAS bf16x8*)(L + ((ks * 2 + h) * 16 + r) * 16) : zf, fr = lo16 ? *(const LAS bf16x8*)(L + 2048 + ((ks * 2 + h) * 16 + r) * 16) : zf;
            aU = MFMA32(fa, tb[ks], aU); aY = MFMA32(fr, tb[ks], aY); }
        bf16x8 ub;
        { const u32x4 p1 = *(const LAS u32x4*)(L + 9216 + lane * 16); float u[8];
            u[0] = -aU[0] - __builtin_bit_cast(float, p1.x << 16); u[1] = -aU[1] - __builtin_bit_cast(float, p1.x & 0xffff0000u); u[2] = -aU[2] - __builtin_bit_cast(float, p1.y << 16); u[3] = -aU[3] - __builtin_bit_cast(float, p1.y & 0xffff0000u);
            u[4] = -aU[4] - __builtin_bit_cast(float, p1.z << 16); u[5] = -aU[5] - __builtin_bit_cast(float, p1.z & 0xffff0000u); u[6] = -aU[6] - __builtin_bit_cast(float, p1.w << 16); u[7] = -aU[7] - __builtin_bit_cast(float, p1.w & 0xffff0000u);
            u32x4 w_; w_.x = cvtpk(u[0], u[1]); w_.y = cvtpk(u[2], u[3]); w_.z = cvtpk(u[4], u[5]); w_.w = cvtpk(u[6], u[7]); ub = __builtin_bit_cast(bf16x8, w_); }
        { const bf16x8 fh = lo16 ? *(const LAS bf16x8*)(L + 8192 + (h * 16 + r) * 16) : zf; aY = MFMA32(fh, ub, aY); }
        { const bf16x8 fv = *(const LAS bf16x8*)(L + 9216 + 2048 + lane * 16);
            const bf16x8 b0 = *(const LAS bf16x8*)(L + 4096 + lane * 16), b1 = *(const LAS bf16x8*)(L + 4096 + 1024 + lane * 16), k0 = *(const LAS bf16x8*)(L + 6144 + lane * 16), k1 = *(const LAS bf16x8*)(L + 6144 + 1024 + lane * 16);
            T0 = MFMA32(b0, ub, T0); T1 = MFMA32(b1, ub, T1); T0 = MFMA32(k0, fv, T0); T1 = MFMA32(k1, fv, T1);
#pragma unroll
            for (int q = 0; q < 4; ++q) { const f32x4 g0 = *(const LAS f32x4*)(L + 8704 + (h * 16 + 4 * q) * 4), g1 = *(const LAS f32x4*)(L + 8704 + ((2 + h) * 16 + 4 * q) * 4);
                T0[4 * q] *= g0.x; T0[4 * q + 1] *= g0.y; T0[4 * q + 2] *= g0.z; T0[4 * q + 3] *= g0.w; T1[4 * q] *= g1.x; T1[4 * q + 1] *= g1.y; T1[4 * q + 2] *= g1.z; T1[4 * q + 3] *= g1.w; } }
#pragma unroll
        for (int i = 0; i < 8; ++i) yp[((size_t)ck * 16 + (i & 3) + 8 * (i >> 2) + 4 * h) * DRW] = aY[i];
        asm volatile("s_waitcnt lgkmcnt(0)" ::: "memory");
        if (ck + 2 < 256) SQ_DMA(ck & 1, ck + 2);
    }
#undef SQ_DMA
    asm volatile("s_waitcnt vmcnt(0)" ::: "memory");
    __builtin_amdgcn_s_setprio(0);
}

template <bool WITH_V> __device__ __forceinline__ void dma_tile(LAS unsigned char* RW, const bf16* Kb, int key0, unsigned koff, const bf16* Vt, unsigned voff) {
    const char* kp = (const char*)(Kb + (size_t)key0 * 64) + koff;
#pragma unroll
    for (int q = 0; q < 4; ++q) __builtin_amdgcn_global_load_lds((const unsigned*)(kp + 1024 * q), (LAS unsigned*)(RW + q * 1024), 16, 0, 0);
    if (WITH_V) { const char* vp = (const char*)(Vt + (size_t)(key0 >> 5) * 2048) + voff;
#pragma unroll
        for (int q = 0; q < 4; ++q) __builtin_amdgcn_global_load_lds((const unsigned*)(vp + 1024 * q), (LAS unsigned*)(RW + (4 + q) * 1024), 16, 0, 0); }
}
template <bool WITH_V> __device__ __forceinline__ void read_tile(const LAS unsigned char* RW, unsigned krd, unsigned vrd, bf16x8 (&kf)[4], bf16x8 (&vf)[2][2], bool younger) {
    if (younger) { if (WITH_V) asm volatile("s_waitcnt vmcnt(8)" ::: "memory"); else asm volatile("s_waitcnt vmcnt(4)" ::: "memory"); } else asm volatile("s_waitcnt vmcnt(0)" ::: "memory");
    const int rk = (krd >> 7) & 7, hh = krd & 1;
#pragma unroll
    for (int ks = 0; ks < 4; ++ks) kf[ks] = *(const LAS bf16x8*)(RW + (krd & ~1u) + (((2 * ks + hh) ^ rk) << 4));
    if (WITH_V) {
#pragma unroll
        for (int q = 0; q < 4; ++q) { const int dt = q >> 1, s = q & 1; const unsigned row = (vrd >> 6) + 32 * dt; vf[dt][s] = *(const LAS bf16x8*)(RW + 4096 + row * 64 + ((((2 * hh + s)) ^ ((row >> 2) & 3)) << 4)); } }
    asm volatile("s_waitcnt lgkmcnt(0)" ::: "memory");
}
__device__ __forceinline__ f32x16 qk_tile(const bf16x8 (&kf)[4], const bf16x8 (&qf)[4]) {
    f32x16 S;
#pragma unroll
    for (int i = 0; i < 16; ++i) S[i] = 0.f;
#pragma unroll
    for (int ks = 0; ks < 4; ++ks) S = MFMA32(kf[ks], qf[ks], S);
    return S;
}
__device__ __forceinline__ void pv_tile(const float (&p)[16], const bf16x8 (&vf)[2][2], f32x16 (&O)[2]) {
#pragma unroll
    for (int s = 0; s < 2; ++s) { u32x4 w; w.x = cvtpk(p[8 * s], p[8 * s + 1]); w.y = cvtpk(p[8 * s + 2], p[8 * s + 3]); w.z = cvtpk(p[8 * s + 4], p[8 * s + 5]); w.w = cvtpk(p[8 * s + 6], p[8 * s + 7]);
        const bf16x8 pf = __builtin_bit_cast(bf16x8, w);
#pragma unroll
        for (int dt = 0; dt < 2; ++dt) O[dt] = MFMA32(vf[dt][s], pf, O[dt]); }
}
__device__ __forceinline__ void att_rest(f32x16& S, const bf16x8 (&vf)[2][2], int key0, int h, bool masked, int klo, int khi, bool colsel, float& m, float& l, f32x16 (&O)[2]) {
    if (masked) { const int kb = key0 + 4 * h;
#pragma unroll
        for (int i = 0; i < 16; ++i) { const int key = kb + (i & 3) + 8 * (i >> 2); S[i] = (key <= khi && key >= klo) ? S[i] : -INFINITY; } }
    float tmax = fmaxf(fmaxf(fmaxf(S[0], S[1]), fmaxf(S[2], S[3])), fmaxf(fmaxf(S[4], S[5]), fmaxf(S[6], S[7])));
    tmax = fmaxf(tmax, fmaxf(fmaxf(fmaxf(S[8], S[9]), fmaxf(S[10], S[11])), fmaxf(fmaxf(S[12], S[13]), fmaxf(S[14], S[15]))));
    tmax = half_max(tmax); tmax = colsel ? tmax : -INFINITY;
    if (__builtin_amdgcn_ballot_w64(tmax > m + 8.0f) != 0ull) {
        const float mn = fmaxf(m, tmax); const float ms = mn == -INFINITY ? 0.f : mn; const float alpha = __builtin_amdgcn_exp2f(m - ms);
        l *= alpha; m = mn;
#pragma unroll
        for (int dt = 0; dt < 2; ++dt)
#pragma unroll
            for (int i = 0; i < 16; ++i) O[dt][i] *= alpha;
    }
    float msx = m == -INFINITY ? 0.f : m; msx = colsel ? msx : INFINITY;
    float p[16]; float ps = 0.f;
#pragma unroll
    for (int i = 0; i < 16; ++i) { p[i] = __builtin_amdgcn_exp2f(S[i] - msx); ps += p[i]; }
    l += half_sum(ps);
    pv_tile(p, vf, O);
}
constexpr int NSA_RING0 = 16384;
static_assert(NSA_RING0 + 8 * 16384 <= LDS_SCRATCH, "attention LDS map");
__device__ __forceinline__ void phase_nsa(const Args& a, int qi, int l, LAS unsigned char* lds, int slot, int lane) {
    OPQ_SI(slot); OPQ_V(lane);
    unsigned char* ws = a.ws + opaque0();
    LAS float* impl = (LAS float*)(lds + slot * 2048);
    LAS unsigned char* RW = lds + NSA_RING0 + slot * 16384;
    const bf16* QR = (const bf16*)(ws + WS_QR); const float* P = (const float*)(ws + WS_P); const float* gate_b = INPTR(a, I_GB) + (size_t)l * 36; bf16* CAT = (bf16*)(ws + WS_CAT);
    unsigned* qctr = (unsigned*)(ws + WS_CTL) + 8192 + 64 * qi;
    const int r = lane & 31, h = lane >> 5, g = r & 3, ql = r >> 2;
    const unsigned koff = (unsigned)((lane >> 3) * 128 + (((lane & 7) ^ ((lane >> 3) & 7)) << 4)), voff = (unsigned)((lane >> 2) * 64 + (((lane & 3) ^ (((lane >> 2) >> 2) & 3)) << 4));
    const unsigned krd = (unsigned)(r * 128) | (unsigned)h, vrd = (unsigned)(r * 64);
    const int myx = (int)(xb_xcc_id() & 7u); int qsel = 0;
    for (;;) {
        int item = 0, qx = 0;
        for (;;) { qx = (myx + qsel) & 7; if (lane == 0) item = (int)atomicAdd(qctr + 8 * qx, 1u); item = __builtin_amdgcn_readfirstlane(item); if (item < 96 * 8 || qsel >= 7) break; ++qsel; }
        if (item >= 96 * 8) break;
        const int up = item >> 3, wave = item & 7, k3 = up / 3, e3 = up - 3 * k3;
        const int bk = e3 < 2 ? qx : 8 + (qx >> 1); const int qt = e3 == 0 ? 63 - 2 * k3 : (e3 == 1 ? 62 - 2 * k3 : 62 - 2 * k3 + (qx & 1));
        const int b = bk / 3, kvh = bk - b * 3;
        const int tile0 = qt * 64, cur = qt; const int qp = tile0 + 8 * wave + ql; const size_t mq = (size_t)b * SEQ + qp; const int head = kvh * 4 + g;
        bf16x8 qf[4];
#pragma unroll
        for (int ks = 0; ks < 4; ++ks) qf[ks] = *(const bf16x8*)(QR + mq * 768 + head * 64 + 16 * ks + 8 * h);
        float g0, g1, g2;
        { const float* gl = P + mq * INP + PO_GL + head * 3; const float* gb = gate_b + head * 3; g0 = sigmoidf_(gl[0] + gb[0]); g1 = sigmoidf_(gl[1] + gb[1]); g2 = sigmoidf_(gl[2] + gb[2]); }
        f32x16 out[2], O[2]; bf16x8 kf[4]; bf16x8 vf[2][2];
#pragma unroll
        for (int dt = 0; dt < 2; ++dt)
#pragma unroll
            for (int i = 0; i < 16; ++i) out[dt][i] = 0.f;
        unsigned long long mymask = (2ull << cur) - 1ull, umask = mymask;
        const int qpw = tile0 + 8 * wave + 7;
        {
            const bf16* Kb = (const bf16*)(ws + WS_KC) + (size_t)(b * 3 + kvh) * NCMPP * 64; const bf16* Vt = (const bf16*)(ws + WS_VCT) + (size_t)(b * 3 + kvh) * 8 * 2048;
            const int nvw = qpw >= 31 ? ((qpw - 31) >> 4) + 1 : 0; const int nvq = qp >= 31 ? ((qp - 31) >> 4) + 1 : 0; const int ntile = (nvw + 31) >> 5;
            const bool need_imp = cur >= 16;
            if (ntile > 0) {
                float m = -INFINITY, ls = 0.f;
                dma_tile<false>(RW, Kb, 0, koff, Vt, voff);
#pragma unroll 1
                for (int kt = 0; kt < ntile; ++kt) { read_tile<false>(RW, krd, vrd, kf, vf, false); if (kt + 1 < ntile) dma_tile<false>(RW, Kb, 32 * (kt + 1), koff, Vt, voff); else dma_tile<true>(RW, Kb, 0, koff, Vt, voff);
                    const f32x16 S = qk_tile(kf, qf);
                    float tmax = -INFINITY; float sv[16];
#pragma unroll
                    for (int i = 0; i < 16; ++i) { const int n = 32 * kt + (i & 3) + 8 * (i >> 2) + 4 * h; sv[i] = n < nvq ? S[i] : -INFINITY; tmax = fmaxf(tmax, sv[i]); }
                    tmax = half_max(tmax); const float mn = fmaxf(m, tmax); const float ms = mn == -INFINITY ? 0.f : mn; float ps = 0.f;
#pragma unroll
                    for (int i = 0; i < 16; ++i) ps += __builtin_amdgcn_exp2f(sv[i] - ms);
                    ls = ls * __builtin_amdgcn_exp2f(m - ms) + half_sum(ps); m = mn; }
                const float ms = m == -INFINITY ? 0.f : m; const float inv = 1.0f / fmaxf(ls, 1.17549435e-38f);
                float carry = 0.f;
#pragma unroll
                for (int dt = 0; dt < 2; ++dt)
#pragma unroll
                    for (int i = 0; i < 16; ++i) O[dt][i] = 0.f;
                if (need_imp) {
#pragma unroll
                    for (int i = 0; i < 8; ++i) impl[i * 64 + lane] = 0.f;
                    WSYNC(); }
#pragma unroll 1
                for (int kt = 0; kt < ntile; ++kt) {
                    read_tile<true>(RW, krd, vrd, kf, vf, false); if (kt + 1 < ntile) dma_tile<true>(RW, Kb, 32 * (kt + 1), koff, Vt, voff);
                    const f32x16 S = qk_tile(kf, qf);
                    float p[16];
#pragma unroll
                    for (int i = 0; i < 16; ++i) { const int n = 32 * kt + (i & 3) + 8 * (i >> 2) + 4 * h; p[i] = n < nvq ? __builtin_amdgcn_exp2f(S[i] - ms) * inv : 0.f; }
                    if (need_imp) {
                        float val[4];
#pragma unroll
                        for (int t = 0; t < 4; ++t) { const float sp = 0.5f * p[4 * t + 3]; const float base = (p[4 * t] + p[4 * t + 1]) + (p[4 * t + 2] + sp); const float rv = other_half(sp, h);
                            val[t] = base + (h ? rv : carry); carry = h ? 0.f : rv; }
#pragma unroll
                        for (int t = 0; t < 4; ++t) { float v = val[t]; v += dpp_f<0xB1>(v); v += dpp_f<0x4E>(v); if (g == 0) impl[ql * 64 + 8 * kt + 2 * t + h] = v; }
                    }
                    pv_tile(p, vf, O);
                }
#pragma unroll
                for (int dt = 0; dt < 2; ++dt)
#pragma unroll
                    for (int i = 0; i < 16; ++i) out[dt][i] = O[dt][i] * g0;
                if (need_imp) {
                    WSYNC();
#pragma unroll 1
                    for (int q = 0; q < 8; ++q) { const float v = impl[q * 64 + lane]; const bool forced = lane == 0 || lane == cur || lane == cur - 1; impl[q * 64 + lane] = lane > cur ? -INFINITY : (forced ? 1e9f : v); }
                    WSYNC();
                    umask = 0ull;
#pragma unroll 1
                    for (int q = 0; q < 8; ++q) { const float sc = impl[q * 64 + lane]; int rank = 0;
#pragma unroll 4
                        for (int i4 = 0; i4 < 16; ++i4) { const f32x4 o = *(const LAS f32x4*)(impl + q * 64 + 4 * i4);
                            rank += (o.x > sc || (o.x == sc && 4 * i4 + 0 < lane)) ? 1 : 0; rank += (o.y > sc || (o.y == sc && 4 * i4 + 1 < lane)) ? 1 : 0;
                            rank += (o.z > sc || (o.z == sc && 4 * i4 + 2 < lane)) ? 1 : 0; rank += (o.w > sc || (o.w == sc && 4 * i4 + 3 < lane)) ? 1 : 0; }
                        const unsigned long long mk = __ballot(lane <= cur && rank < 16);
                        umask |= mk; if (ql == q) mymask = mk; }
                    WSYNC();
                }
            }
        }
        {
            const bf16* Kb = (const bf16*)(ws + WS_KS) + (size_t)(b * 3 + kvh) * SEQ * 64; const bf16* Vt = (const bf16*)(ws + WS_VST) + (size_t)(b * 3 + kvh) * 128 * 2048;
            float m = -INFINITY, ls = 0.f;
#pragma unroll
            for (int dt = 0; dt < 2; ++dt)
#pragma unroll
                for (int i = 0; i < 16; ++i) O[dt][i] = 0.f;
            unsigned long long um = umask; int hf = 0;
#define SEL_NEXT(have, jb, key0) do { have = um != 0ull; if (have) { jb = __builtin_ctzll(um); key0 = 64 * jb + 32 * hf; if (hf == 0 && 64 * jb + 32 <= qpw) hf = 1; else { hf = 0; um &= um - 1ull; } } } while (0)
            bool h0, h1; int j0 = 0, k0 = 0, j1 = 0, k1 = 0, sl = 0;
            SEL_NEXT(h0, j0, k0); if (h0) dma_tile<true>(RW, Kb, k0, koff, Vt, voff);
            SEL_NEXT(h1, j1, k1); if (h1) dma_tile<true>(RW + 8192, Kb, k1, koff, Vt, voff);
#pragma unroll 1
            while (h0) {
                read_tile<true>(RW + sl * 8192, krd, vrd, kf, vf, h1);
                bool h2; int j2 = 0, k2 = 0; SEL_NEXT(h2, j2, k2); if (h2) dma_tile<true>(RW + sl * 8192, Kb, k2, koff, Vt, voff);
                f32x16 S = qk_tile(kf, qf);
                att_rest(S, vf, k0, h, j0 == cur, -0x7fffffff, qp, (mymask >> j0) & 1ull, m, ls, O);
                h0 = h1; j0 = j1; k0 = k1; h1 = h2; j1 = j2; k1 = k2; sl ^= 1;
            }
#undef SEL_NEXT
            const float sc = g1 / fmaxf(ls, 1.17549435e-38f);
#pragma unroll
            for (int dt = 0; dt < 2; ++dt)
#pragma unroll
                for (int i = 0; i < 16; ++i) out[dt][i] += O[dt][i] * sc;
        }
        {
            const bf16* Kb = (const bf16*)(ws + WS_KW) + (size_t)(b * 3 + kvh) * SEQ * 64; const bf16* Vt = (const bf16*)(ws + WS_VWT) + (size_t)(b * 3 + kvh) * 128 * 2048;
            float m = -INFINITY, ls = 0.f;
#pragma unroll
            for (int dt = 0; dt < 2; ++dt)
#pragma unroll
                for (int i = 0; i < 16; ++i) O[dt][i] = 0.f;
            const int q0w = tile0 + 8 * wave; const int lo = q0w - 511 > 0 ? q0w - 511 : 0;
            const int tEnd = (q0w + 7) >> 5; int t = lo >> 5;
            dma_tile<true>(RW, Kb, 32 * t, koff, Vt, voff); if (t + 1 <= tEnd) dma_tile<true>(RW + 8192, Kb, 32 * (t + 1), koff, Vt, voff);
            int sl = 0;
#pragma unroll 1
            for (; t <= tEnd; ++t) {
                read_tile<true>(RW + sl * 8192, krd, vrd, kf, vf, t + 1 <= tEnd);
                if (t + 2 <= tEnd) dma_tile<true>(RW + sl * 8192, Kb, 32 * (t + 2), koff, Vt, voff);
                f32x16 S = qk_tile(kf, qf);
                att_rest(S, vf, 32 * t, h, !(32 * t >= q0w + 7 - 511 && 32 * t + 31 <= q0w), qp - 511, qp, true, m, ls, O);
                sl ^= 1;
            }
            const float sc = g2 / fmaxf(ls, 1.17549435e-38f);
            bf16* op = CAT + mq * DM + DRW + DPOOL + head * 64 + 4 * h;
#pragma unroll
            for (int dt = 0; dt < 2; ++dt)
#pragma unroll
                for (int t2 = 0; t2 < 4; ++t2) { u32x2 w; w.x = cvtpk(out[dt][4 * t2] + O[dt][4 * t2] * sc, out[dt][4 * t2 + 1] + O[dt][4 * t2 + 1] * sc); w.y = cvtpk(out[dt][4 * t2 + 2] + O[dt][4 * t2 + 2] * sc, out[dt][4 * t2 + 3] + O[dt][4 * t2 + 3] * sc);
                    *(u32x2*)(op + 32 * dt + 8 * t2) = w; }
        }
    }
}

__device__ __forceinline__ void phase_rwkv_out(const Args& a, int l, int gw, int NGW, int lane) {
    OPQ_SI(gw); OPQ_V(lane);
    unsigned char* ws = a.ws + opaque0(); const float* YS = (const float*)(ws + WS_YS); const float* vV = (const float*)(ws + WS_SV + 5 * SV_STRIDE); const float* vG = (const float*)(ws + WS_G); const float* SC = (const float*)(ws + WS_SC);
    const float* gng = INPTR(a, I_GNG) + (size_t)l * DRW; const float* gnb = INPTR(a, I_GNB) + (size_t)l * DRW; bf16* CAT = (bf16*)(ws + WS_CAT);
    for (int id = gw; id < MTOK * 12; id += NGW) { const int m = id / 12, h = id - m * 12, c = h * 64 + lane; const size_t o = (size_t)m * DRW + c;
        const float y = YS[o]; const float mean = wave_sum(y) * (1.f / 64.f); const float d = y - mean; const float var = wave_sum(d * d) * (1.f / 64.f);
        const float yn = d * (1.f / sqrtf(var + GN_EPS)) * gng[c] + gnb[c]; const float bonus = SC[((size_t)m * 12 + h) * 4 + 2] * vV[o];
        CAT[(size_t)m * DM + c] = (bf16)f2bf((yn + bonus) * vG[o]); }
}

template <int PHMASK> __global__ void __launch_bounds__(NTHR, 2) fwd(Args args) {
    extern __shared__ __attribute__((aligned(16))) unsigned char lds_raw[];
    LAS unsigned char* lds = (LAS unsigned char*)lds_raw;
    const int tid = threadIdx.x, lane = tid & 63, wave = __builtin_amdgcn_readfirstlane(tid >> 6);
    const int G = gridDim.x, bid = blockIdx.x; const int gw = bid * NWAVES + wave, NGW = G * NWAVES;
    unsigned char* ws = args.ws;
    for (int u = tid; u < (LDS_BYTES - LDS_SCRATCH) / 4; u += NTHR) ((LAS unsigned*)(lds + LDS_SCRATCH))[u] = 0u;
    __syncthreads();
    const int lo = args.ph_lo, hi = args.ph_hi;
    XcdBarrier bar; bar.bar = (unsigned*)(ws + WS_CTL) + 4096; bar.x = 0; bar.st = nullptr;
    if (hi - lo > 1) bar = xcd_barrier_post((unsigned*)(ws + WS_CTL) + 4096, (volatile LAS unsigned*)(lds + MISC_OFF) + 8);
#define IN(k) (lo <= (k) && (k) < hi)
#define PHEN(j) (((PHMASK) >> (j)) & 1)
#ifndef REP_MASK
#define REP_MASK 0
#endif
#define SEAM(k) do { if ((k) + 1 < hi) xcd_barrier(bar); } while (0)
    bf16* XB = (bf16*)(ws + WS_XB); bf16* Hb = (bf16*)(ws + WS_H); float* Y = (float*)(ws + WS_Y); float* Pm = (float*)(ws + WS_P); bf16* CAT = (bf16*)(ws + WS_CAT);

    if (PHEN(0) && IN(0)) { phase_prologue(args, bid * NTHR + tid, G * NTHR); SEAM(0); }
    for (int l = 0; l < NLAYER; ++l) {
        const int pb = 1 + 14 * l;
        for (int rep = 0; rep < (((REP_MASK) >> 1) & 1 ? 2 : 1); ++rep) if (PHEN(1) && IN(pb + 0)) { phase_wconv(args, l, lds, gw, NGW, wave, lane); SEAM(pb + 0); }
        for (int rep = 0; rep < (((REP_MASK) >> 2) & 1 ? 2 : 1); ++rep) if (PHEN(2) && IN(pb + 1)) {
            pg8::Gemm g{XB, (const bf16*)(ws + WS_WUP1), MTOK, NUP, DM}; pg8::StaticOrder S; S.init(MTOK, NUP, G, bid); pg8::EpiSwiGLU E{Hb, DFF};
            pg8::gemm_phase<pg8::EpiSwiGLU, pg8::StaticOrder, true, true>(lds, g, S, E); SEAM(pb + 1); }
        for (int rep = 0; rep < (((REP_MASK) >> 3) & 1 ? 2 : 1); ++rep) if (PHEN(3) && IN(pb + 2)) {
            pg8::Gemm g{Hb, (const bf16*)(ws + WS_WDN1), MTOK, DM, DFF}; pg8::StaticOrder S; S.init(MTOK, DM, G, bid); pg8::EpiResid E{l == 0 ? INPTR(args, I_X) : args.out, Y, DM, ALPHA, 0.5f};
            pg8::gemm_phase<pg8::EpiResid, pg8::StaticOrder, true, true>(lds, g, S, E); SEAM(pb + 2); }
        for (int rep = 0; rep < (((REP_MASK) >> 4) & 1 ? 2 : 1); ++rep) if (PHEN(4) && IN(pb + 3)) { phase_ln(Y, INPTR(args, I_LN1G) + (size_t)l * DM, INPTR(args, I_LN1B) + (size_t)l * DM, args.out, XB, gw, NGW, lane); SEAM(pb + 3); }
        for (int rep = 0; rep < (((REP_MASK) >> 5) & 1 ? 2 : 1); ++rep) if (PHEN(5) && IN(pb + 4)) {
            pg8::Gemm g{XB, (const bf16*)(ws + WS_WIN), MTOK, INP, DM}; pg8::StaticOrder S; S.init(MTOK, INP, G, bid); pg8::EpiF32 E{Pm, INP};
            pg8::gemm_phase<pg8::EpiF32, pg8::StaticOrder, true, true>(lds, g, S, E); SEAM(pb + 4); }
        for (int rep = 0; rep < (((REP_MASK) >> 6) & 1 ? 2 : 1); ++rep) if (PHEN(6) && IN(pb + 5)) { phase_m1(args, l, lds, bid, G, tid, wave, lane); SEAM(pb + 5); }
        for (int rep = 0; rep < (((REP_MASK) >> 7) & 1 ? 2 : 1); ++rep) if (PHEN(7) && IN(pb + 6)) { phase_scan_prep(args, lds, gw, NGW, wave, lane); SEAM(pb + 6); }
        for (int rep = 0; rep < (((REP_MASK) >> 8) & 1 ? 2 : 1); ++rep) if (PHEN(8) && IN(pb + 7)) { for (int r2 = 0; r2 < (((REP_MASK) >> 20) & 1 ? 2 : 1); ++r2) { if (bid < 96 && wave == 0) scan_seq(args, lds, bid, lane); } for (int r3 = 0; r3 < (((REP_MASK) >> 21) & 1 ? 2 : 1); ++r3) if (!(bid < 96 && wave == 1)) phase_nsa(args, l + 4 * rep + 8 * r3, l, lds, wave, lane); SEAM(pb + 7); }
        for (int rep = 0; rep < (((REP_MASK) >> 9) & 1 ? 2 : 1); ++rep) if (PHEN(9) && IN(pb + 8)) { phase_rwkv_out(args, l, gw, NGW, lane); SEAM(pb + 8); }
        for (int rep = 0; rep < (((REP_MASK) >> 10) & 1 ? 2 : 1); ++rep) if (PHEN(10) && IN(pb + 9)) {
            pg8::Gemm g{CAT, (const bf16*)(ws + WS_WOUT), MTOK, DM, DM}; pg8::StaticOrder S; S.init(MTOK, DM, G, bid); pg8::EpiResid E{args.out, Y, DM, ALPHA, 1.0f};
            pg8::gemm_phase<pg8::EpiResid, pg8::StaticOrder, true, true>(lds, g, S, E); SEAM(pb + 9); }
        for (int rep = 0; rep < (((REP_MASK) >> 11) & 1 ? 2 : 1); ++rep) if (PHEN(11) && IN(pb + 10)) { phase_ln(Y, INPTR(args, I_LN2G) + (size_t)l * DM, INPTR(args, I_LN2B) + (size_t)l * DM, args.out, XB, gw, NGW, lane); SEAM(pb + 10); }
        for (int rep = 0; rep < (((REP_MASK) >> 12) & 1 ? 2 : 1); ++rep) if (PHEN(12) && IN(pb + 11)) {
            pg8::Gemm g{XB, (const bf16*)(ws + WS_WUP2), MTOK, NUP, DM}; pg8::StaticOrder S; S.init(MTOK, NUP, G, bid); pg8::EpiSwiGLU E{Hb, DFF};
            pg8::gemm_phase<pg8::EpiSwiGLU, pg8::StaticOrder, true, true>(lds, g, S, E); SEAM(pb + 11); }
        for (int rep = 0; rep < (((REP_MASK) >> 13) & 1 ? 2 : 1); ++rep) if (PHEN(13) && IN(pb + 12)) {
            pg8::Gemm g{Hb, (const bf16*)(ws + WS_WDN2), MTOK, DM, DFF}; pg8::StaticOrder S; S.init(MTOK, DM, G, bid); pg8::EpiResid E{args.out, Y, DM, ALPHA, 0.5f};
            pg8::gemm_phase<pg8::EpiResid, pg8::StaticOrder, true, true>(lds, g, S, E); SEAM(pb + 12); }
        for (int rep = 0; rep < (((REP_MASK) >> 14) & 1 ? 2 : 1); ++rep) if (PHEN(14) && IN(pb + 13)) { phase_ln(Y, INPTR(args, I_LN3G) + (size_t)l * DM, INPTR(args, I_LN3B) + (size_t)l * DM, args.out, XB, gw, NGW, lane); SEAM(pb + 13); }
    }
#undef IN
#undef SEAM
}

#ifndef ONE_MASK
#define ONE_MASK 0xFFFFF
#endif
#ifndef MK_ONE_LAUNCH
#define MK_ONE_LAUNCH 1
#endif
typedef void (*kern_t)(Args);
extern "C" void kernel_launch(void* const* d_in, const int* in_sizes, int n_in, void* d_out, int out_size, void* d_ws, size_t ws_size, hipStream_t stream) {
    static int grid = 0;
#if MK_ONE_LAUNCH
    static const kern_t kerns[1] = {fwd<ONE_MASK>};
    constexpr int NK = 1;
#else
    static const kern_t kerns[15] = {fwd<1 << 0>, fwd<1 << 1>, fwd<1 << 2>, fwd<1 << 3>, fwd<1 << 4>, fwd<1 << 5>, fwd<1 << 6>, fwd<1 << 7>, fwd<1 << 8>, fwd<1 << 9>, fwd<1 << 10>, fwd<1 << 11>, fwd<1 << 12>, fwd<1 << 13>, fwd<1 << 14>};
    constexpr int NK = 15;
#endif
    if (grid == 0) {
        if (n_in != 34 || out_size != MTOK * DM || ws_size < WS_END) { fprintf(stderr, "kernel_launch: unexpected shapes (n_in %d, out %d, ws %zu; need ws >= %zu)\n", n_in, out_size, ws_size, (size_t)WS_END); grid = -1; return; }
        int dev = 0, cus = 0;
        if (hipGetDevice(&dev) != hipSuccess || hipDeviceGetAttribute(&cus, hipDeviceAttributeMultiprocessorCount, dev) != hipSuccess) { grid = -1; return; }
        for (int i = 0; i < NK; ++i) if (hipFuncSetAttribute((const void*)kerns[i], hipFuncAttributeMaxDynamicSharedMemorySize, LDS_BYTES) != hipSuccess) { fprintf(stderr, "kernel_launch: hipFuncSetAttribute failed\n"); grid = -1; return; }
        int per_cu = 0;
        if (hipOccupancyMaxActiveBlocksPerMultiprocessor(&per_cu, (const void*)kerns[0], NTHR, LDS_BYTES) != hipSuccess || per_cu < 1) fprintf(stderr, "kernel_launch: occupancy query says %d blocks per CU\n", per_cu);
        (void)hipGetLastError();
        grid = cus;
    }
    if (grid < 0) return;
    (void)hipMemsetAsync((char*)d_ws + WS_CTL, 0, CTL_ZERO_BYTES, stream);
    Args a{};
    for (int i = 0; i < 34; ++i) a.in[i] = (const float*)d_in[i];
    a.out = (float*)d_out; a.ws = (unsigned char*)d_ws;
#if MK_ONE_LAUNCH
    a.ph_lo = 0; a.ph_hi = NPH;
    hipLaunchKernelGGL(kerns[0], dim3(grid), dim3(NTHR), LDS_BYTES, stream, a);
#else
#ifndef HOST_REP
#define HOST_REP 0
#endif
    for (int k = 0; k < NPH; ++k) { a.ph_lo = k; a.ph_hi = k + 1; const int j = k == 0 ? 0 : (k - 1) % 14 + 1;
        for (int rep = 0; rep < (((HOST_REP) >> j) & 1 ? 2 : 1); ++rep) {
            if (rep && j == 8) (void)hipMemsetAsync((char*)d_ws + WS_CTL + (8192 + 64 * ((k - 1) / 14)) * 4, 0, 256, stream);
            hipLaunchKernelGGL(kerns[j], dim3(grid), dim3(NTHR), LDS_BYTES, stream, a); } }
#endif
}
```

Measured before the change: 14.77 ms.

## Defer LayerNorm application into residual GEMM epilogue via per-row stats

LayerNorm phases now write only the bf16 normalized activations plus per-row mean/rstd (and copies of gamma/beta). They skip the fp32 normalized residual, except in the last layer. The residual GEMM epilogues rebuild the normalized residual in place from the un-normalized Y buffer using those stats, which removes one fp32 activation write per LN. The change also widens the weight transpose tiles to 64x64 with vectorized loads, and folds the compression position-embedding bias into the input loads instead of precomputing a bias vector. The epilogue now does extra gamma/beta/stat loads, and Y is read and written in place.

```diff
diff --git a/kernel.hip b/kernel.hip
--- a/kernel.hip
+++ b/kernel.hip
@@ -52,17 +52,21 @@
 };
 struct EpiResid {
     static constexpr bool PERM = false, AFTER_DRAIN = false;
-    const float* X; float* Y; int ldc; float alpha, s;
+    const float* X; float* Y; int ldc; float alpha, s; int ln;
     __device__ __forceinline__ void operator()(const f32x4 (&acc)[2][2][4][2], const Unit& u, int wr, int wc, int fr, int fq) const {
         const int row0 = u.pm * BM + wr * 64 + fr, col0 = u.pn * BM + wc * 32 + 4 * fq;
 #pragma unroll
         for (int ai = 0; ai < 2; ++ai)
 #pragma unroll
-            for (int m = 0; m < 4; ++m) { const size_t off = (size_t)(row0 + ai * HALF + m * 16) * ldc + col0;
+            for (int m = 0; m < 4; ++m) { const int row = row0 + ai * HALF + m * 16; const size_t off = (size_t)row * ldc + col0;
+                const float* stats = Y + (size_t)16384 * 2048; const float* lng = stats + 2 * 16384; const float* lnb = lng + 2048;
+                f32x2 st = {0.f, 1.f}; if (ln) st = *(const f32x2*)(stats + 2 * (size_t)row);
 #pragma unroll
                 for (int bj = 0; bj < 2; ++bj)
 #pragma unroll
-                    for (int n = 0; n < 2; ++n) { const f32x4 xv = *(const f32x4*)(X + off + bj * HALF + n * 16); *(f32x4*)(Y + off + bj * HALF + n * 16) = xv * alpha + acc[ai][bj][m][n] * s; }
+                    for (int n = 0; n < 2; ++n) { f32x4 xv = *(const f32x4*)(X + off + bj * HALF + n * 16);
+                        if (ln) { const f32x4 gv = *(const f32x4*)(lng + col0 + bj * HALF + n * 16), bv = *(const f32x4*)(lnb + col0 + bj * HALF + n * 16); xv = (xv - st.x) * st.y * gv + bv; }
+                        *(f32x4*)(Y + off + bj * HALF + n * 16) = xv * alpha + acc[ai][bj][m][n] * s; }
                 asm volatile("" ::: "memory"); }
     }
 };
@@ -239,7 +243,9 @@
 constexpr size_t WS_W2T = WS_SW, WS_A2T = WS_W2T + 768 * 64 * 2, WS_G2T = WS_A2T + 768 * 64 * 2, WS_PWT = WS_G2T + 768 * 128 * 2;
 constexpr size_t WS_W1T = WS_PWT + 4 * 128 * 128 * 2, WS_W2CT = WS_W1T + 2 * 256 * 2048 * 2, WS_CBIAS = WS_W2CT + 2 * 64 * 256 * 2;
 constexpr size_t WS_SPREC = 1073 * MiB;
-constexpr size_t SPREC_BYTES = 15360, WS_END = WS_SPREC + (size_t)NB * 12 * 256 * SPREC_BYTES + MiB;
+constexpr size_t SPREC_BYTES = 15360, WS_YR = WS_SPREC + (size_t)NB * 12 * 256 * SPREC_BYTES + MiB;
+constexpr size_t WS_STATS = WS_YR + 128 * MiB;
+constexpr size_t WS_END = WS_STATS + MiB;
 static_assert(WS_CBIAS + 2 * 256 * 4 <= WS_END, "small weights map");
 
 constexpr int LDS_SCRATCH = 147456;
@@ -349,14 +355,15 @@
 enum { I_X = 0, I_UP1, I_DN1, I_LN1G, I_LN1B, I_WIN, I_MU, I_W0, I_W2, I_A0, I_A2, I_G2, I_KK, I_KA, I_RK, I_GNG, I_GNB, I_PW, I_PB, I_PS, I_PEK, I_PEV, I_CK1, I_CK2, I_CV1, I_CV2, I_GB, I_WOUT, I_LN2G, I_LN2B, I_UP2, I_DN2, I_LN3G, I_LN3B };
 
 __device__ __forceinline__ void transpose_item(const float* W, int K, int Nsrc, bf16* WT, int dst0, LAS float* scr, int k0, int n0, int lane) {
-    const int n = n0 + (lane & 31); const bool ok = n < Nsrc;
+    const int c4 = lane & 15, rq = lane >> 4; const int n = n0 + 4 * c4; const bool ok = n < Nsrc;
+    const float* wp = W + (size_t)(k0 + rq) * Nsrc + n;
 #pragma unroll 8
-    for (int i = 0; i < 32; ++i) { const int kk = 2 * i + (lane >> 5); scr[kk * 33 + (lane & 31)] = ok ? W[(size_t)(k0 + kk) * Nsrc + n] : 0.f; }
+    for (int i = 0; i < 16; ++i) { const f32x4 v = ok ? *(const f32x4*)(wp + (size_t)(4 * i) * Nsrc) : (f32x4){0.f, 0.f, 0.f, 0.f}; LAS float* d = scr + (4 * i + rq) * 65 + 4 * c4; d[0] = v.x; d[1] = v.y; d[2] = v.z; d[3] = v.w; }
     LDS_WAIT();
     const int c = lane & 7;
 #pragma unroll
-    for (int j = 0; j < 4; ++j) { const int nn = (lane >> 3) + 8 * j; const LAS float* s = scr + (8 * c) * 33 + nn;
-        u32x4 o; o.x = pk2(s[0 * 33], s[1 * 33]); o.y = pk2(s[2 * 33], s[3 * 33]); o.z = pk2(s[4 * 33], s[5 * 33]); o.w = pk2(s[6 * 33], s[7 * 33]);
+    for (int j = 0; j < 8; ++j) { const int nn = (lane >> 3) + 8 * j; const LAS float* s = scr + (8 * c) * 65 + nn;
+        u32x4 o; o.x = pk2(s[0 * 65], s[1 * 65]); o.y = pk2(s[2 * 65], s[3 * 65]); o.z = pk2(s[4 * 65], s[5 * 65]); o.w = pk2(s[6 * 65], s[7 * 65]);
         *(u32x4*)(WT + (size_t)(dst0 + nn) * K + k0 + 8 * c) = o; }
     LDS_WAIT();
 }
@@ -364,37 +371,33 @@
 
 __device__ __forceinline__ void phase_wconv(const Args& a, int l, LAS unsigned char* lds, int gw, int NGW, int wave, int lane) {
     OPQ_SI(gw); OPQ_SI(wave); OPQ_V(lane);
-    LAS float* scr = (LAS float*)(lds + wave * 16384);
+    LAS float* scr = (LAS float*)(lds + wave * 16640);
     unsigned char* ws = a.ws + opaque0();
-    constexpr int I_UP = (DM / 64) * (NUP / 32), I_DN = (DFF / 64) * (DM / 32), I_IN = (DM / 64) * (INP / 32), I_OUT = (DM / 64) * (DM / 32);
-    constexpr int NIT = 2 * I_UP + 2 * I_DN + I_IN + I_OUT + 24 + 24 + 48 + 32 + 512 + 16;
+    constexpr int I_UP = (DM / 64) * (NUP / 64), I_DN = (DFF / 64) * (DM / 64), I_IN = (DM / 64) * (INP / 64), I_OUT = (DM / 64) * (DM / 64);
+    constexpr int NIT = 2 * I_UP + 2 * I_DN + I_IN + I_OUT + 12 + 12 + 24 + 16 + 256 + 8;
     for (int it = gw; it < NIT; it += NGW) {
         int r = it;
-        if (r < 2 * I_UP) { const int which = r / I_UP; r -= which * I_UP; const int nblk = NUP / 32, kb = r / nblk, nb = r % nblk;
+        if (r < 2 * I_UP) { const int which = r / I_UP; r -= which * I_UP; const int nblk = NUP / 64, kb = r / nblk, nb = r % nblk;
             const float* W = a.in[which ? I_UP2 : I_UP1] + (size_t)l * DM * NUP; bf16* WT = (bf16*)(ws + (which ? WS_WUP2 : WS_WUP1));
-            transpose_item(W, DM, NUP, WT, up_dst_row(32 * nb), scr, 64 * kb, 32 * nb, lane); continue; }
+            transpose_item(W, DM, NUP, WT, up_dst_row(64 * nb), scr, 64 * kb, 64 * nb, lane); continue; }
         r -= 2 * I_UP;
-        if (r < 2 * I_DN) { const int which = r / I_DN; r -= which * I_DN; const int nblk = DM / 32, kb = r / nblk, nb = r % nblk;
+        if (r < 2 * I_DN) { const int which = r / I_DN; r -= which * I_DN; const int nblk = DM / 64, kb = r / nblk, nb = r % nblk;
             const float* W = a.in[which ? I_DN2 : I_DN1] + (size_t)l * DFF * DM; bf16* WT = (bf16*)(ws + (which ? WS_WDN2 : WS_WDN1));
-            transpose_item(W, DFF, DM, WT, 32 * nb, scr, 64 * kb, 32 * nb, lane); continue; }
+            transpose_item(W, DFF, DM, WT, 64 * nb, scr, 64 * kb, 64 * nb, lane); continue; }
         r -= 2 * I_DN;
-        if (r < I_IN) { const int nblk = INP / 32, kb = r / nblk, nb = r % nblk;
-            transpose_item(INPTR(a, I_WIN) + (size_t)l * DM * INC, DM, INC, (bf16*)(ws + WS_WIN), 32 * nb, scr, 64 * kb, 32 * nb, lane); continue; }
+        if (r < I_IN) { const int nblk = INP / 64, kb = r / nblk, nb = r % nblk;
+            transpose_item(INPTR(a, I_WIN) + (size_t)l * DM * INC, DM, INC, (bf16*)(ws + WS_WIN), 64 * nb, scr, 64 * kb, 64 * nb, lane); continue; }
         r -= I_IN;
-        if (r < I_OUT) { const int nblk = DM / 32, kb = r / nblk, nb = r % nblk;
-            transpose_item(INPTR(a, I_WOUT) + (size_t)l * DM * DM, DM, DM, (bf16*)(ws + WS_WOUT), 32 * nb, scr, 64 * kb, 32 * nb, lane); continue; }
+        if (r < I_OUT) { const int nblk = DM / 64, kb = r / nblk, nb = r % nblk;
+            transpose_item(INPTR(a, I_WOUT) + (size_t)l * DM * DM, DM, DM, (bf16*)(ws + WS_WOUT), 64 * nb, scr, 64 * kb, 64 * nb, lane); continue; }
         r -= I_OUT;
-        if (r < 24) { transpose_item(INPTR(a, I_W2) + (size_t)l * 64 * DRW, 64, DRW, (bf16*)(ws + WS_W2T), 32 * r, scr, 0, 32 * r, lane); continue; } r -= 24;
-        if (r < 24) { transpose_item(INPTR(a, I_A2) + (size_t)l * 64 * DRW, 64, DRW, (bf16*)(ws + WS_A2T), 32 * r, scr, 0, 32 * r, lane); continue; } r -= 24;
-        if (r < 48) { const int kb = r / 24, nb = r % 24; transpose_item(INPTR(a, I_G2) + (size_t)l * 128 * DRW, 128, DRW, (bf16*)(ws + WS_G2T), 32 * nb, scr, 64 * kb, 32 * nb, lane); continue; } r -= 48;
-        if (r < 32) { const int gi = r >> 3, q = r & 7, kb = q >> 2, nb = q & 3; transpose_item(INPTR(a, I_PW) + ((size_t)l * 4 + gi) * 128 * 128, 128, 128, (bf16*)(ws + WS_PWT) + gi * 128 * 128, 32 * nb, scr, 64 * kb, 32 * nb, lane); continue; } r -= 32;
-        if (r < 512) { const int ten = r >> 8, q = r & 255, kb = q >> 3, nb = q & 7; transpose_item(INPTR(a, ten ? I_CV1 : I_CK1) + (size_t)l * 2048 * 256, 2048, 256, (bf16*)(ws + WS_W1T) + (size_t)ten * 256 * 2048, 32 * nb, scr, 64 * kb, 32 * nb, lane); continue; } r -= 512;
-        { const int ten = r >> 3, q = r & 7, kb = q >> 1, nb = q & 1; transpose_item(INPTR(a, ten ? I_CV2 : I_CK2) + (size_t)l * 256 * 64, 256, 64, (bf16*)(ws + WS_W2CT) + (size_t)ten * 64 * 256, 32 * nb, scr, 64 * kb, 32 * nb, lane); }
-    }
-    if (gw / NWAVES == NGW / NWAVES - 1) { const int tid2 = wave * 64 + lane, ten = tid2 >> 8, f = tid2 & 255;
-        const float* pe = INPTR(a, ten ? I_PEV : I_PEK) + (size_t)l * 2048; const float* w1 = INPTR(a, ten ? I_CV1 : I_CK1) + (size_t)l * 2048 * 256 + f; float acc = 0.f;
-        for (int k = 0; k < 2048; ++k) acc = fmaf(pe[k], w1[(size_t)k * 256], acc);
-        ((float*)(ws + WS_CBIAS))[ten * 256 + f] = acc; }
+        if (r < 12) { transpose_item(INPTR(a, I_W2) + (size_t)l * 64 * DRW, 64, DRW, (bf16*)(ws + WS_W2T), 64 * r, scr, 0, 64 * r, lane); continue; } r -= 12;
+        if (r < 12) { transpose_item(INPTR(a, I_A2) + (size_t)l * 64 * DRW, 64, DRW, (bf16*)(ws + WS_A2T), 64 * r, scr, 0, 64 * r, lane); continue; } r -= 12;
+        if (r < 24) { const int kb = r / 12, nb = r % 12; transpose_item(INPTR(a, I_G2) + (size_t)l * 128 * DRW, 128, DRW, (bf16*)(ws + WS_G2T), 64 * nb, scr, 64 * kb, 64 * nb, lane); continue; } r -= 24;
+        if (r < 16) { const int gi = r >> 2, q = r & 3, kb = q >> 1, nb = q & 1; transpose_item(INPTR(a, I_PW) + ((size_t)l * 4 + gi) * 128 * 128, 128, 128, (bf16*)(ws + WS_PWT) + gi * 128 * 128, 64 * nb, scr, 64 * kb, 64 * nb, lane); continue; } r -= 16;
+        if (r < 256) { const int ten = r >> 7, q = r & 127, kb = q >> 2, nb = q & 3; transpose_item(INPTR(a, ten ? I_CV1 : I_CK1) + (size_t)l * 2048 * 256, 2048, 256, (bf16*)(ws + WS_W1T) + (size_t)ten * 256 * 2048, 64 * nb, scr, 64 * kb, 64 * nb, lane); continue; } r -= 256;
+        { const int ten = r >> 2, kb = r & 3; transpose_item(INPTR(a, ten ? I_CV2 : I_CK2) + (size_t)l * 256 * 64, 256, 64, (bf16*)(ws + WS_W2CT) + (size_t)ten * 64 * 256, 0, scr, 64 * kb, 0, lane); }
+    }
 }
 
 __device__ __forceinline__ void phase_prologue(const Args& a, int gtid, int NGT) {
@@ -408,11 +411,12 @@
         const float rf = (float)rr; rope[i] = (f32x2){cosf(rf), sinf(rf)}; }
 }
 
-__device__ __forceinline__ void phase_ln(const float* Y, const float* g, const float* b, float* X, bf16* XB, int gw, int NGW, int lane) {
+__device__ __forceinline__ void phase_ln(const float* Y, const float* g, const float* b, float* X, bf16* XB, float* stats, int gw, int NGW, int lane) {
     OPQ_SI(gw); OPQ_V(lane);
     f32x4 gv[8], bv[8];
 #pragma unroll
     for (int j = 0; j < 8; ++j) { gv[j] = ((const f32x4*)g)[64 * j + lane]; bv[j] = ((const f32x4*)b)[64 * j + lane]; }
+    if (gw < NWAVES) { f32x4* gd = (f32x4*)(stats + 2 * MTOK) + gw * 64 + lane; gd[0] = ((const f32x4*)g)[gw * 64 + lane]; gd[512] = ((const f32x4*)b)[gw * 64 + lane]; }
     for (int m = gw; m < MTOK; m += NGW) {
         const f32x4* yr = (const f32x4*)(Y + (size_t)m * DM) + lane; f32x4 v[8]; float s = 0.f;
 #pragma unroll
@@ -421,9 +425,13 @@
 #pragma unroll
         for (int j = 0; j < 8; ++j) { v[j] = v[j] - mean; s2 += (v[j].x * v[j].x + v[j].y * v[j].y) + (v[j].z * v[j].z + v[j].w * v[j].w); }
         const float rstd = 1.f / sqrtf(wave_sum(s2) * (1.f / DM) + LN_EPS);
-        f32x4* xr = (f32x4*)(X + (size_t)m * DM) + lane; u32x2* xb = (u32x2*)(XB + (size_t)m * DM) + lane;
-#pragma unroll
-        for (int j = 0; j < 8; ++j) { const f32x4 o = v[j] * rstd * gv[j] + bv[j]; xr[64 * j] = o; u32x2 w; w.x = pk2(o.x, o.y); w.y = pk2(o.z, o.w); xb[64 * j] = w; }
+        if (lane == 0) *(f32x2*)(stats + 2 * (size_t)m) = (f32x2){mean, rstd};
+        u32x2* xb = (u32x2*)(XB + (size_t)m * DM) + lane;
+        if (X) { f32x4* xr = (f32x4*)(X + (size_t)m * DM) + lane;
+#pragma unroll
+            for (int j = 0; j < 8; ++j) { const f32x4 o = v[j] * rstd * gv[j] + bv[j]; xr[64 * j] = o; } }
+#pragma unroll
+        for (int j = 0; j < 8; ++j) { const f32x4 o = v[j] * rstd * gv[j] + bv[j]; u32x2 w; w.x = pk2(o.x, o.y); w.y = pk2(o.z, o.w); xb[64 * j] = w; }
     }
 }
 
@@ -584,18 +592,19 @@
     {
         int lane_d = lane; OPQ_V(lane_d); const int r = lane_d & 31, h = lane_d >> 5;
         LAS bf16* HL = (LAS bf16*)lds;
-        const float* cbias = (const float*)(ws + WS_CBIAS); bf16* KC = (bf16*)(ws + WS_KC); bf16* VCT = (bf16*)(ws + WS_VCT);
+        bf16* KC = (bf16*)(ws + WS_KC); bf16* VCT = (bf16*)(ws + WS_VCT);
         for (int u = bid; u < 2 * NB * 3 * 8; u += G) {
             const int ten = u / 96, q = u - ten * 96, b = q / 24, q2 = q - b * 24, hh = q2 >> 3, nt = q2 & 7, n0 = 32 * nt;
             const bf16* W1T = (const bf16*)(ws + WS_W1T) + (size_t)ten * 256 * 2048 + (size_t)(32 * wave + r) * 2048 + 8 * h;
             const int tk0 = 16 * (n0 + r);
             const float* pa = P + ((size_t)b * SEQ + tk0) * INP + (ten ? PO_VC : PO_KC) + hh * 64 + 8 * h;
+            const float* pep = INPTR(a, ten ? I_PEV : I_PEK) + (size_t)l * 2048 + 8 * h;
             f32x16 acc;
 #pragma unroll
             for (int i = 0; i < 16; ++i) acc[i] = 0.f;
             f32x4 xa[2][8]; bf16x8 wb[2][4];
-#define CMP_LOAD(sl, ll) do { const bool ok_ = tk0 + (ll) < SEQ; const float* pl_ = pa + (size_t)(ll) * INP; _Pragma("unroll") for (int ds = 0; ds < 4; ++ds) { \
-        xa[sl][2 * ds] = ok_ ? *(const f32x4*)(pl_ + 16 * ds) : (f32x4){0.f, 0.f, 0.f, 0.f}; xa[sl][2 * ds + 1] = ok_ ? *(const f32x4*)(pl_ + 16 * ds + 4) : (f32x4){0.f, 0.f, 0.f, 0.f}; \
+#define CMP_LOAD(sl, ll) do { const bool ok_ = tk0 + (ll) < SEQ; const float* pl_ = pa + (size_t)(ll) * INP; const float* pe_ = pep + 64 * (ll); _Pragma("unroll") for (int ds = 0; ds < 4; ++ds) { \
+        xa[sl][2 * ds] = (ok_ ? *(const f32x4*)(pl_ + 16 * ds) : (f32x4){0.f, 0.f, 0.f, 0.f}) + *(const f32x4*)(pe_ + 16 * ds); xa[sl][2 * ds + 1] = (ok_ ? *(const f32x4*)(pl_ + 16 * ds + 4) : (f32x4){0.f, 0.f, 0.f, 0.f}) + *(const f32x4*)(pe_ + 16 * ds + 4); \
         wb[sl][ds] = *(const bf16x8*)(W1T + 64 * (ll) + 16 * ds); } } while (0)
             CMP_LOAD(0, 0);
 #pragma unroll 1
@@ -608,9 +617,9 @@
                 for (int ds = 0; ds < 4; ++ds) acc = MFMA32(cvt8(xa[1][2 * ds], xa[1][2 * ds + 1]), wb[1][ds], acc);
             }
 #undef CMP_LOAD
-            { const float cb = cbias[ten * 256 + 32 * wave + r];
-#pragma unroll
-                for (int i = 0; i < 16; ++i) { const float x = acc[i] + cb; const float gl = 0.5f * x * (1.0f + tanhf(0.7978845608028654f * (x + 0.044715f * x * x * x)));
+            {
+#pragma unroll
+                for (int i = 0; i < 16; ++i) { const float x = acc[i]; const float gl = 0.5f * x * (1.0f + tanhf(0.7978845608028654f * (x + 0.044715f * x * x * x)));
                     HL[((i & 3) + 8 * (i >> 2) + 4 * h) * HP + 32 * wave + r] = (bf16)f2bf(gl); } }
             __syncthreads();
             if (wave < 2) {
@@ -1014,7 +1023,7 @@
 #define REP_MASK 0
 #endif
 #define SEAM(k) do { if ((k) + 1 < hi) xcd_barrier(bar); } while (0)
-    bf16* XB = (bf16*)(ws + WS_XB); bf16* Hb = (bf16*)(ws + WS_H); float* Y = (float*)(ws + WS_Y); float* Pm = (float*)(ws + WS_P); bf16* CAT = (bf16*)(ws + WS_CAT);
+    bf16* XB = (bf16*)(ws + WS_XB); bf16* Hb = (bf16*)(ws + WS_H); float* Y = (float*)(ws + WS_YR); float* STATS = (float*)(ws + WS_STATS); float* Pm = (float*)(ws + WS_P); bf16* CAT = (bf16*)(ws + WS_CAT);
 
     if (PHEN(0) && IN(0)) { phase_prologue(args, bid * NTHR + tid, G * NTHR); SEAM(0); }
     for (int l = 0; l < NLAYER; ++l) {
@@ -1024,9 +1033,9 @@
             pg8::Gemm g{XB, (const bf16*)(ws + WS_WUP1), MTOK, NUP, DM}; pg8::StaticOrder S; S.init(MTOK, NUP, G, bid); pg8::EpiSwiGLU E{Hb, DFF};
             pg8::gemm_phase<pg8::EpiSwiGLU, pg8::StaticOrder, true, true>(lds, g, S, E); SEAM(pb + 1); }
         for (int rep = 0; rep < (((REP_MASK) >> 3) & 1 ? 2 : 1); ++rep) if (PHEN(3) && IN(pb + 2)) {
-            pg8::Gemm g{Hb, (const bf16*)(ws + WS_WDN1), MTOK, DM, DFF}; pg8::StaticOrder S; S.init(MTOK, DM, G, bid); pg8::EpiResid E{l == 0 ? INPTR(args, I_X) : args.out, Y, DM, ALPHA, 0.5f};
+            pg8::Gemm g{Hb, (const bf16*)(ws + WS_WDN1), MTOK, DM, DFF}; pg8::StaticOrder S; S.init(MTOK, DM, G, bid); pg8::EpiResid E{l == 0 ? INPTR(args, I_X) : Y, Y, DM, ALPHA, 0.5f, l == 0 ? 0 : 1};
             pg8::gemm_phase<pg8::EpiResid, pg8::StaticOrder, true, true>(lds, g, S, E); SEAM(pb + 2); }
-        for (int rep = 0; rep < (((REP_MASK) >> 4) & 1 ? 2 : 1); ++rep) if (PHEN(4) && IN(pb + 3)) { phase_ln(Y, INPTR(args, I_LN1G) + (size_t)l * DM, INPTR(args, I_LN1B) + (size_t)l * DM, args.out, XB, gw, NGW, lane); SEAM(pb + 3); }
+        for (int rep = 0; rep < (((REP_MASK) >> 4) & 1 ? 2 : 1); ++rep) if (PHEN(4) && IN(pb + 3)) { phase_ln(Y, INPTR(args, I_LN1G) + (size_t)l * DM, INPTR(args, I_LN1B) + (size_t)l * DM, nullptr, XB, STATS, gw, NGW, lane); SEAM(pb + 3); }
         for (int rep = 0; rep < (((REP_MASK) >> 5) & 1 ? 2 : 1); ++rep) if (PHEN(5) && IN(pb + 4)) {
             pg8::Gemm g{XB, (const bf16*)(ws + WS_WIN), MTOK, INP, DM}; pg8::StaticOrder S; S.init(MTOK, INP, G, bid); pg8::EpiF32 E{Pm, INP};
             pg8::gemm_phase<pg8::EpiF32, pg8::StaticOrder, true, true>(lds, g, S, E); SEAM(pb + 4); }
@@ -1035,16 +1044,16 @@
         for (int rep = 0; rep < (((REP_MASK) >> 8) & 1 ? 2 : 1); ++rep) if (PHEN(8) && IN(pb + 7)) { for (int r2 = 0; r2 < (((REP_MASK) >> 20) & 1 ? 2 : 1); ++r2) { if (bid < 96 && wave == 0) scan_seq(args, lds, bid, lane); } for (int r3 = 0; r3 < (((REP_MASK) >> 21) & 1 ? 2 : 1); ++r3) if (!(bid < 96 && wave == 1)) phase_nsa(args, l + 4 * rep + 8 * r3, l, lds, wave, lane); SEAM(pb + 7); }
         for (int rep = 0; rep < (((REP_MASK) >> 9) & 1 ? 2 : 1); ++rep) if (PHEN(9) && IN(pb + 8)) { phase_rwkv_out(args, l, gw, NGW, lane); SEAM(pb + 8); }
         for (int rep = 0; rep < (((REP_MASK) >> 10) & 1 ? 2 : 1); ++rep) if (PHEN(10) && IN(pb + 9)) {
-            pg8::Gemm g{CAT, (const bf16*)(ws + WS_WOUT), MTOK, DM, DM}; pg8::StaticOrder S; S.init(MTOK, DM, G, bid); pg8::EpiResid E{args.out, Y, DM, ALPHA, 1.0f};
+            pg8::Gemm g{CAT, (const bf16*)(ws + WS_WOUT), MTOK, DM, DM}; pg8::StaticOrder S; S.init(MTOK, DM, G, bid); pg8::EpiResid E{Y, Y, DM, ALPHA, 1.0f, 1};
             pg8::gemm_phase<pg8::EpiResid, pg8::StaticOrder, true, true>(lds, g, S, E); SEAM(pb + 9); }
-        for (int rep = 0; rep < (((REP_MASK) >> 11) & 1 ? 2 : 1); ++rep) if (PHEN(11) && IN(pb + 10)) { phase_ln(Y, INPTR(args, I_LN2G) + (size_t)l * DM, INPTR(args, I_LN2B) + (size_t)l * DM, args.out, XB, gw, NGW, lane); SEAM(pb + 10); }
+        for (int rep = 0; rep < (((REP_MASK) >> 11) & 1 ? 2 : 1); ++rep) if (PHEN(11) && IN(pb + 10)) { phase_ln(Y, INPTR(args, I_LN2G) + (size_t)l * DM, INPTR(args, I_LN2B) + (size_t)l * DM, nullptr, XB, STATS, gw, NGW, lane); SEAM(pb + 10); }
         for (int rep = 0; rep < (((REP_MASK) >> 12) & 1 ? 2 : 1); ++rep) if (PHEN(12) && IN(pb + 11)) {
             pg8::Gemm g{XB, (const bf16*)(ws + WS_WUP2), MTOK, NUP, DM}; pg8::StaticOrder S; S.init(MTOK, NUP, G, bid); pg8::EpiSwiGLU E{Hb, DFF};
             pg8::gemm_phase<pg8::EpiSwiGLU, pg8::StaticOrder, true, true>(lds, g, S, E); SEAM(pb + 11); }
         for (int rep = 0; rep < (((REP_MASK) >> 13) & 1 ? 2 : 1); ++rep) if (PHEN(13) && IN(pb + 12)) {
-            pg8::Gemm g{Hb, (const bf16*)(ws + WS_WDN2), MTOK, DM, DFF}; pg8::StaticOrder S; S.init(MTOK, DM, G, bid); pg8::EpiResid E{args.out, Y, DM, ALPHA, 0.5f};
+            pg8::Gemm g{Hb, (const bf16*)(ws + WS_WDN2), MTOK, DM, DFF}; pg8::StaticOrder S; S.init(MTOK, DM, G, bid); pg8::EpiResid E{Y, Y, DM, ALPHA, 0.5f, 1};
             pg8::gemm_phase<pg8::EpiResid, pg8::StaticOrder, true, true>(lds, g, S, E); SEAM(pb + 12); }
-        for (int rep = 0; rep < (((REP_MASK) >> 14) & 1 ? 2 : 1); ++rep) if (PHEN(14) && IN(pb + 13)) { phase_ln(Y, INPTR(args, I_LN3G) + (size_t)l * DM, INPTR(args, I_LN3B) + (size_t)l * DM, args.out, XB, gw, NGW, lane); SEAM(pb + 13); }
+        for (int rep = 0; rep < (((REP_MASK) >> 14) & 1 ? 2 : 1); ++rep) if (PHEN(14) && IN(pb + 13)) { phase_ln(Y, INPTR(args, I_LN3G) + (size_t)l * DM, INPTR(args, I_LN3B) + (size_t)l * DM, l == NLAYER - 1 ? args.out : nullptr, XB, STATS, gw, NGW, lane); SEAM(pb + 13); }
     }
 #undef IN
 #undef SEAM
```

After: 14.33 ms. 1.03x faster.
